# Kernel optimization log

Hardware: AMD Instinct MI355X
Metric: run time of the kernel (lower is better)

The kernel has to match this reference:

```python
"""Two layers of a hybrid autoregressive decoder trunk (causal everywhere).

Layer 0 (even): pre-RMSNorm -> one combined input projection whose columns are split between
  (A) a multi-scale causal pooling mixer (4 channel groups, trailing windows 2/4/8/16,
      mean minus identity, per-group linear map, per-channel scale) and
  (B) gated DeltaNet linear attention (4 heads of 128, short causal conv on q/k/v,
      per-head data-dependent decay, delta-rule update, chunked WY form + scan over chunks,
      gated per-head RMSNorm output);
  the two outputs are concatenated and mapped by one output projection.
Layer 1 (odd): pre-RMSNorm -> one combined input projection feeding
  (C) native sparse attention (16 query heads of 64, 4 GQA groups) with a compressed-block
      branch, a selected-block branch (top-k blocks gathered per token, shared per group) and
      a sliding-window branch, each with its own K/V, mixed by learned sigmoid gates; ALiBi
      distance penalties on every branch; one output projection.
Every layer then cross-attends (4 heads) into 256 memory tokens and applies a squared-ReLU MLP,
each a pre-RMSNorm residual sub-layer. A final RMSNorm closes the trunk.

Inputs:  x (BATCH, SEQ, D_MODEL), mem (BATCH, 256, D_MODEL), per-layer weights (stacked over layers).
Output:  (BATCH, SEQ, D_MODEL).
"""
import math
import jax
import jax.numpy as jnp
from jax import lax

D_MODEL = 1024
BATCH = 8
SEQ = 4096
DEPTH = 2

MEM_LEN = 256
EPS = 1e-6
NEG_INF = -1e30
FORCE_SCORE = 1e4

POOL_WIDTH = D_MODEL // 2
POOL_WINDOWS = (2, 4, 8, 16)
POOL_GROUPS = len(POOL_WINDOWS)
POOL_GROUP_DIM = POOL_WIDTH // POOL_GROUPS
DN_WIDTH = D_MODEL - POOL_WIDTH
DN_HEAD_DIM = 128
DN_HEADS = DN_WIDTH // DN_HEAD_DIM
DN_CONV = 4
DN_CHUNK = 64
A_SIZES = (POOL_WIDTH, DN_WIDTH, DN_WIDTH, DN_WIDTH, DN_WIDTH, DN_HEADS, DN_HEADS)
IN_A_COLS = POOL_WIDTH + 4 * DN_WIDTH + 2 * DN_HEADS

NSA_HEAD_DIM = 64
NSA_HEADS = D_MODEL // NSA_HEAD_DIM
NSA_GROUPS = 4
NSA_REP = NSA_HEADS // NSA_GROUPS
NSA_KV = NSA_GROUPS * NSA_HEAD_DIM
CMP_LEN = 32
CMP_STRIDE = 16
CMP_HIDDEN = 2 * NSA_HEAD_DIM
SLC_LEN = 64
SLC_TOP = 16
WINDOW = 512
NSA_QBLOCK = 32
C_SIZES = (D_MODEL, NSA_KV, NSA_KV, NSA_KV, NSA_KV, NSA_KV, NSA_KV, 3 * NSA_HEADS)
IN_C_COLS = D_MODEL + 6 * NSA_KV + 3 * NSA_HEADS

XA_HEADS = 4
XA_HEAD_DIM = D_MODEL // XA_HEADS
FF_DIM = 4 * D_MODEL

N_EVEN = (DEPTH + 1) // 2
N_ODD = DEPTH // 2


def rmsnorm(x, g):
    xf = x.astype(jnp.float32)
    y = xf * lax.rsqrt(jnp.mean(xf * xf, axis=-1, keepdims=True) + EPS)
    return (y * g.astype(jnp.float32)).astype(x.dtype)


def l2norm(x):
    return x * lax.rsqrt(jnp.sum(x * x, axis=-1, keepdims=True) + EPS)


def alibi_slopes(n_heads):
    h = jnp.arange(1, n_heads + 1, dtype=jnp.float32)
    return jnp.exp2(-8.0 * h / n_heads)


def split_cols(z, sizes):
    outs, start = [], 0
    for n in sizes:
        outs.append(z[..., start:start + n])
        start += n
    return outs


def causal_depthwise_conv(x, w):
    width, ch = w.shape
    return lax.conv_general_dilated(
        x, w[:, None, :].astype(x.dtype), window_strides=(1,), padding=[(width - 1, 0)],
        dimension_numbers=('NWC', 'WIO', 'NWC'), feature_group_count=ch)


def multiscale_pool(u, pool_w, pool_scale):
    b, s, _ = u.shape
    uf = u.astype(jnp.float32)
    pos1 = jnp.arange(1, s + 1, dtype=jnp.float32)[None, :, None]
    outs = []
    for gi, win in enumerate(POOL_WINDOWS):
        ug = uf[..., gi * POOL_GROUP_DIM:(gi + 1) * POOL_GROUP_DIM]
        csum = jnp.pad(jnp.cumsum(ug, axis=1), ((0, 0), (1, 0), (0, 0)))
        lower = jnp.pad(csum, ((0, 0), (win - 1, 0), (0, 0)))[:, :s]
        mean = (csum[:, 1:] - lower) / jnp.minimum(pos1, float(win))
        outs.append(mean - ug)
    y = jnp.stack(outs, axis=2)
    y = jnp.einsum('bsgc,gcd->bsgd', y, pool_w.astype(jnp.float32)).reshape(b, s, POOL_WIDTH)
    return (y * pool_scale.astype(jnp.float32)).astype(u.dtype)


def gated_delta_rule(q, k, v, beta, log_decay):
    b, h, s, dk = q.shape
    dv = v.shape[-1]
    c = DN_CHUNK
    n = s // c
    q = q * (dk ** -0.5)
    q, k, v = (a.reshape(b, h, n, c, a.shape[-1]) for a in (q, k, v))
    beta = beta.reshape(b, h, n, c)
    gc = jnp.cumsum(log_decay.reshape(b, h, n, c), axis=-1)
    causal = jnp.tril(jnp.ones((c, c), dtype=bool))
    strict = jnp.tril(jnp.ones((c, c), dtype=bool), -1)
    diff = gc[..., :, None] - gc[..., None, :]
    decay_mat = jnp.where(causal, jnp.exp(jnp.where(causal, diff, 0.0)), 0.0)
    kb = k * beta[..., None]
    a_low = jnp.where(strict, jnp.einsum('bhnid,bhnjd->bhnij', kb, k) * decay_mat, 0.0)
    eye = jnp.eye(c, dtype=jnp.float32)
    t_mat = lax.linalg.triangular_solve(eye + a_low, jnp.broadcast_to(eye, a_low.shape),
                                        left_side=True, lower=True, unit_diagonal=True)
    w_c = jnp.matmul(t_mat, kb * jnp.exp(gc)[..., None])
    u_c = jnp.matmul(t_mat, v * beta[..., None])
    attn = jnp.where(causal, jnp.einsum('bhnid,bhnjd->bhnij', q, k) * decay_mat, 0.0)

    def step(state, xs):
        q_i, k_i, w_i, u_i, attn_i, gc_i = xs
        v_new = u_i - jnp.matmul(w_i, state)
        o_i = jnp.matmul(q_i * jnp.exp(gc_i)[..., None], state) + jnp.matmul(attn_i, v_new)
        g_last = gc_i[..., -1]
        k_dec = k_i * jnp.exp(g_last[..., None] - gc_i)[..., None]
        state = state * jnp.exp(g_last)[..., None, None] + jnp.einsum('bhcd,bhce->bhde', k_dec, v_new)
        return state, o_i

    xs = tuple(jnp.moveaxis(a, 2, 0) for a in (q, k, w_c, u_c, attn, gc))
    state0 = jnp.zeros((b, h, dk, dv), jnp.float32)
    _, o = lax.scan(step, state0, xs)
    return jnp.moveaxis(o, 0, 2).reshape(b, h, s, dv)


def gated_deltanet(q, k, v, gate, beta_logit, alpha_logit, conv_w, a_log, dt_bias, o_norm):
    b, s, _ = q.shape
    f32 = jnp.float32
    qkv = jax.nn.silu(causal_depthwise_conv(jnp.concatenate([q, k, v], axis=-1), conv_w))
    qkv = jnp.transpose(qkv.astype(f32).reshape(b, s, 3, DN_HEADS, DN_HEAD_DIM), (2, 0, 3, 1, 4))
    qh, kh, vh = l2norm(qkv[0]), l2norm(qkv[1]), qkv[2]
    beta = jnp.transpose(jax.nn.sigmoid(beta_logit.astype(f32)), (0, 2, 1))
    log_decay = -jnp.exp(a_log.astype(f32)) * jax.nn.softplus(alpha_logit.astype(f32) + dt_bias.astype(f32))
    o = gated_delta_rule(qh, kh, vh, beta, jnp.transpose(log_decay, (0, 2, 1)))
    o = jnp.transpose(o, (0, 2, 1, 3))
    o = rmsnorm(o, o_norm) * jax.nn.silu(gate.astype(f32).reshape(b, s, DN_HEADS, DN_HEAD_DIM))
    return o.reshape(b, s, DN_WIDTH).astype(q.dtype)


def pool_delta_mixer(h, w_in, pool_w, pool_scale, conv_w, a_log, dt_bias, o_norm, w_out):
    z = h @ w_in
    u, q, k, v, gate, beta_l, alpha_l = split_cols(z, A_SIZES)
    y_pool = multiscale_pool(u, pool_w, pool_scale)
    y_dn = gated_deltanet(q, k, v, gate, beta_l, alpha_l, conv_w, a_log, dt_bias, o_norm)
    return jnp.concatenate([y_pool, y_dn], axis=-1) @ w_out


def compress_kv(kv, pe, w1, w2):
    b, s, g, d = kv.shape
    n_str = s // CMP_STRIDE
    per = CMP_LEN // CMP_STRIDE
    n_cmp = n_str - per + 1
    c = kv.reshape(b, n_str, CMP_STRIDE, g, d)
    blocks = jnp.concatenate([c[:, j:j + n_cmp] for j in range(per)], axis=2)
    blocks = blocks + pe[None, None, :, None, :].astype(kv.dtype)
    flat = jnp.transpose(blocks, (0, 1, 3, 2, 4)).reshape(b, n_cmp, g, CMP_LEN * d)
    return jax.nn.silu(flat @ w1) @ w2


def nsa_attention(q, kc, vc, ks, vs, kw, vw, gate_logit, pe_k, w1_k, w2_k, pe_v, w1_v, w2_v):
    b, s, _ = q.shape
    dt = q.dtype
    f32 = jnp.float32
    g_, r_, d_ = NSA_GROUPS, NSA_REP, NSA_HEAD_DIM
    qh = q.reshape(b, s, g_, r_, d_)
    ck = compress_kv(kc.reshape(b, s, g_, d_), pe_k, w1_k, w2_k)
    cv = compress_kv(vc.reshape(b, s, g_, d_), pe_v, w1_v, w2_v)
    n_cmp = ck.shape[1]
    n_slc = s // SLC_LEN
    top_n = min(SLC_TOP, n_slc)
    ks_b = jnp.transpose(ks.reshape(b, n_slc, SLC_LEN, g_, d_), (0, 3, 1, 2, 4))
    vs_b = jnp.transpose(vs.reshape(b, n_slc, SLC_LEN, g_, d_), (0, 3, 1, 2, 4))
    kw_p = jnp.pad(kw.reshape(b, s, g_, d_), ((0, 0), (WINDOW, 0), (0, 0), (0, 0)))
    vw_p = jnp.pad(vw.reshape(b, s, g_, d_), ((0, 0), (WINDOW, 0), (0, 0), (0, 0)))
    gates = jax.nn.sigmoid(gate_logit.astype(f32)).reshape(b, s, g_, r_, 3)
    slopes = alibi_slopes(NSA_HEADS).reshape(g_, r_)
    scale = d_ ** -0.5
    c_lo = jnp.arange(n_cmp) * CMP_STRIDE
    cmp_end = c_lo + CMP_LEN - 1
    s_lo = jnp.arange(n_slc) * SLC_LEN
    overlap = jnp.clip(jnp.minimum(c_lo[:, None] + CMP_LEN, s_lo[None, :] + SLC_LEN)
                       - jnp.maximum(c_lo[:, None], s_lo[None, :]), 0, None).astype(f32) / CMP_LEN
    blk = jnp.arange(n_slc)
    in_blk = jnp.arange(SLC_LEN)
    win_off = jnp.arange(WINDOW + NSA_QBLOCK)
    b_idx = jnp.arange(b)[:, None, None, None]
    g_idx = jnp.arange(g_)[None, :, None, None]

    def one_block(i):
        q0 = i * NSA_QBLOCK
        qb = lax.dynamic_slice_in_dim(qh, q0, NSA_QBLOCK, axis=1)
        t = q0 + jnp.arange(NSA_QBLOCK)
        dist_c = (t[:, None] - cmp_end[None, :]).astype(f32)
        ok_c = dist_c >= 0
        sc = jnp.einsum('bqgrd,bcgd->bgrqc', qb, ck).astype(f32) * scale
        sc = jnp.where(ok_c, sc - slopes[:, :, None, None] * dist_c, NEG_INF)
        p_cmp = jnp.where(jnp.any(ok_c, axis=-1)[:, None], jax.nn.softmax(sc, axis=-1), 0.0)
        o_cmp = jnp.einsum('bgrqc,bcgd->bqgrd', p_cmp.astype(dt), cv)
        imp = jnp.einsum('bgrqc,cn->bgqn', p_cmp, overlap)
        cur = t[:, None] // SLC_LEN
        forced = (blk[None, :] == 0) | (blk[None, :] == cur) | (blk[None, :] == cur - 1)
        causal_blk = blk[None, :] * SLC_LEN <= t[:, None]
        imp = jnp.where(forced, FORCE_SCORE, jnp.where(causal_blk, imp, -1.0))
        _, idx = lax.top_k(imp, top_n)
        kg = ks_b[b_idx, g_idx, idx]
        vg = vs_b[b_idx, g_idx, idx]
        dist_s = (t[None, None, :, None, None] - (idx[..., None] * SLC_LEN + in_blk)).astype(f32)
        ss = jnp.einsum('bqgrd,bgqnld->bgrqnl', qb, kg).astype(f32) * scale
        ss = jnp.where(dist_s[:, :, None] >= 0,
                       ss - slopes[None, :, :, None, None, None] * dist_s[:, :, None], NEG_INF)
        p_slc = jax.nn.softmax(ss.reshape(b, g_, r_, NSA_QBLOCK, -1), axis=-1).reshape(ss.shape)
        o_slc = jnp.einsum('bgrqnl,bgqnld->bqgrd', p_slc.astype(dt), vg)
        kwb = lax.dynamic_slice_in_dim(kw_p, q0, WINDOW + NSA_QBLOCK, axis=1)
        vwb = lax.dynamic_slice_in_dim(vw_p, q0, WINDOW + NSA_QBLOCK, axis=1)
        kpos = q0 - WINDOW + win_off
        dist_w = t[:, None] - kpos[None, :]
        ok_w = (dist_w >= 0) & (dist_w < WINDOW) & (kpos[None, :] >= 0)
        sw = jnp.einsum('bqgrd,bkgd->bgrqk', qb, kwb).astype(f32) * scale
        sw = jnp.where(ok_w, sw - slopes[:, :, None, None] * dist_w.astype(f32), NEG_INF)
        p_win = jax.nn.softmax(sw, axis=-1)
        o_win = jnp.einsum('bgrqk,bkgd->bqgrd', p_win.astype(dt), vwb)
        gb = lax.dynamic_slice_in_dim(gates, q0, NSA_QBLOCK, axis=1)
        o = gb[..., 0:1] * o_cmp + gb[..., 1:2] * o_slc + gb[..., 2:3] * o_win
        return o.reshape(b, NSA_QBLOCK, NSA_HEADS * d_).astype(dt)

    out = lax.map(one_block, jnp.arange(s // NSA_QBLOCK))
    return jnp.moveaxis(out, 0, 1).reshape(b, s, NSA_HEADS * d_)


def nsa_mixer(h, w_in, pe_k, w1_k, w2_k, pe_v, w1_v, w2_v, w_out):
    z = h @ w_in
    q, kc, vc, ks, vs, kw, vw, gl = split_cols(z, C_SIZES)
    return nsa_attention(q, kc, vc, ks, vs, kw, vw, gl, pe_k, w1_k, w2_k, pe_v, w1_v, w2_v) @ w_out


def memory_xattn(h, mem_h, wq, wk, wv, wo):
    b, s, _ = h.shape
    m = mem_h.shape[1]
    q = (h @ wq).reshape(b, s, XA_HEADS, XA_HEAD_DIM)
    k = (mem_h @ wk).reshape(b, m, XA_HEADS, XA_HEAD_DIM)
    v = (mem_h @ wv).reshape(b, m, XA_HEADS, XA_HEAD_DIM)
    sc = jnp.einsum('bshd,bmhd->bhsm', q, k).astype(jnp.float32) * (XA_HEAD_DIM ** -0.5)
    p = jax.nn.softmax(sc, axis=-1).astype(h.dtype)
    o = jnp.einsum('bhsm,bmhd->bshd', p, v).reshape(b, s, D_MODEL)
    return o @ wo


def squared_relu_mlp(h, w1, w2):
    return jnp.square(jax.nn.relu(h @ w1)) @ w2


def setup_inputs(seed: int = 0) -> dict:
    key = jax.random.key(seed)
    keys = iter(jax.random.split(key, 40))
    f32 = jnp.float32

    def dense(shape, fan_in):
        return jax.random.normal(next(keys), shape, f32) * (fan_in ** -0.5)

    def gain(shape):
        return 1.0 + 0.05 * jax.random.normal(next(keys), shape, f32)

    ne, no, dep = N_EVEN, N_ODD, DEPTH
    x = jax.random.normal(next(keys), (BATCH, SEQ, D_MODEL), f32)
    mem = jax.random.normal(next(keys), (BATCH, MEM_LEN, D_MODEL), f32)
    a_ln = gain((ne, D_MODEL))
    a_w_in = dense((ne, D_MODEL, IN_A_COLS), D_MODEL)
    a_pool_w = dense((ne, POOL_GROUPS, POOL_GROUP_DIM, POOL_GROUP_DIM), POOL_GROUP_DIM)
    a_pool_scale = gain((ne, POOL_WIDTH))
    a_conv_w = dense((ne, DN_CONV, 3 * DN_WIDTH), DN_CONV)
    a_a_log = jnp.log(jax.random.uniform(next(keys), (ne, DN_HEADS), f32, 1.0, 16.0))
    dt_init = jnp.exp(jax.random.uniform(next(keys), (ne, DN_HEADS), f32, math.log(1e-3), math.log(1e-1)))
    a_dt_bias = dt_init + jnp.log(-jnp.expm1(-dt_init))
    a_o_norm = gain((ne, DN_HEAD_DIM))
    a_w_out = dense((ne, D_MODEL, D_MODEL), D_MODEL)
    c_ln = gain((no, D_MODEL))
    c_w_in = dense((no, D_MODEL, IN_C_COLS), D_MODEL)
    c_pe_k = 0.1 * jax.random.normal(next(keys), (no, CMP_LEN, NSA_HEAD_DIM), f32)
    c_w1_k = dense((no, CMP_LEN * NSA_HEAD_DIM, CMP_HIDDEN), CMP_LEN * NSA_HEAD_DIM)
    c_w2_k = dense((no, CMP_HIDDEN, NSA_HEAD_DIM), CMP_HIDDEN)
    c_pe_v = 0.1 * jax.random.normal(next(keys), (no, CMP_LEN, NSA_HEAD_DIM), f32)
    c_w1_v = dense((no, CMP_LEN * NSA_HEAD_DIM, CMP_HIDDEN), CMP_LEN * NSA_HEAD_DIM)
    c_w2_v = dense((no, CMP_HIDDEN, NSA_HEAD_DIM), CMP_HIDDEN)
    c_w_out = dense((no, D_MODEL, D_MODEL), D_MODEL)
    xa_ln = gain((dep, D_MODEL))
    xa_mem_ln = gain((dep, D_MODEL))
    xa_wq = dense((dep, D_MODEL, D_MODEL), D_MODEL)
    xa_wk = dense((dep, D_MODEL, D_MODEL), D_MODEL)
    xa_wv = dense((dep, D_MODEL, D_MODEL), D_MODEL)
    xa_wo = dense((dep, D_MODEL, D_MODEL), D_MODEL)
    ff_ln = gain((dep, D_MODEL))
    ff_w1 = dense((dep, D_MODEL, FF_DIM), D_MODEL)
    ff_w2 = dense((dep, FF_DIM, D_MODEL), FF_DIM)
    final_ln = gain((D_MODEL,))
    return {'x': x, 'mem': mem,
            'a_ln': a_ln, 'a_w_in': a_w_in, 'a_pool_w': a_pool_w, 'a_pool_scale': a_pool_scale,
            'a_conv_w': a_conv_w, 'a_a_log': a_a_log, 'a_dt_bias': a_dt_bias, 'a_o_norm': a_o_norm,
            'a_w_out': a_w_out,
            'c_ln': c_ln, 'c_w_in': c_w_in, 'c_pe_k': c_pe_k, 'c_w1_k': c_w1_k, 'c_w2_k': c_w2_k,
            'c_pe_v': c_pe_v, 'c_w1_v': c_w1_v, 'c_w2_v': c_w2_v, 'c_w_out': c_w_out,
            'xa_ln': xa_ln, 'xa_mem_ln': xa_mem_ln, 'xa_wq': xa_wq, 'xa_wk': xa_wk, 'xa_wv': xa_wv,
            'xa_wo': xa_wo,
            'ff_ln': ff_ln, 'ff_w1': ff_w1, 'ff_w2': ff_w2, 'final_ln': final_ln}


def reference(x, mem,
              a_ln, a_w_in, a_pool_w, a_pool_scale, a_conv_w, a_a_log, a_dt_bias, a_o_norm, a_w_out,
              c_ln, c_w_in, c_pe_k, c_w1_k, c_w2_k, c_pe_v, c_w1_v, c_w2_v, c_w_out,
              xa_ln, xa_mem_ln, xa_wq, xa_wk, xa_wv, xa_wo,
              ff_ln, ff_w1, ff_w2, final_ln):
    for l in range(DEPTH):
        i = l // 2
        if l % 2 == 0:
            x = x + pool_delta_mixer(rmsnorm(x, a_ln[i]), a_w_in[i], a_pool_w[i], a_pool_scale[i],
                                     a_conv_w[i], a_a_log[i], a_dt_bias[i], a_o_norm[i], a_w_out[i])
        else:
            x = x + nsa_mixer(rmsnorm(x, c_ln[i]), c_w_in[i], c_pe_k[i], c_w1_k[i], c_w2_k[i],
                              c_pe_v[i], c_w1_v[i], c_w2_v[i], c_w_out[i])
        x = x + memory_xattn(rmsnorm(x, xa_ln[l]), rmsnorm(mem, xa_mem_ln[l]),
                             xa_wq[l], xa_wk[l], xa_wv[l], xa_wo[l])
        x = x + squared_relu_mlp(rmsnorm(x, ff_ln[l]), ff_w1[l], ff_w2[l])
    return rmsnorm(x, final_ln)
```

## Files before the change

kernel.hip:

```cpp
#include <hip/hip_runtime.h>
#include <hip/hip_cooperative_groups.h>
#include <cstdio>
#include <cstdint>
namespace cg = cooperative_groups;
namespace pg8 {
#define PG8_LAS __attribute__((address_space(3)))
typedef unsigned short bf16_t;
typedef short bf16x8 __attribute__((ext_vector_type(8)));
typedef float f32x4 __attribute__((ext_vector_type(4)));
typedef unsigned u32x4 __attribute__((ext_vector_type(4)));
constexpr int BM = 256, BK = 64, HALF = 128, HTB = HALF * BK * 2  , STAGE_BYTES = 8 * HTB, NXCD = 8, WGM = 8;

__host__ __device__ __forceinline__ int lds_byte(int r, int c) { const int st = (r >> 4) * 2 + (c >> 5), rr = r & 15, cc = c & 31, ob = rr * 64 + cc * 2; return st * 1024 + (ob ^ (((ob >> 9) & 1) << 5)); }
__host__ __device__ __forceinline__ void stage_rc(int b, int& R, int& C) { const int st = b / 1024, sb = b % 1024, swz = sb ^ (((sb >> 9) & 1) << 5); R = (st >> 1) * 16 + swz / 64; C = (st & 1) * 32 + (swz % 64) / 2; }
__host__ __device__ __forceinline__ int perm32(int rho) { const int n = rho >> 4, i = rho & 15; return 8 * (i >> 2) + 4 * n + (i & 3); }

struct Unit { int pm, pn, ui, kind; };
struct Gemm { const bf16_t* A; const bf16_t* Bt; int M, N, K; const bf16_t* A2 = nullptr; const bf16_t* Bt2 = nullptr; };

struct StaticOrder {
    int nM, nN, nwg, G, c;
    __host__ __device__ void init(int M, int N, int G_, int c_) { nM = M / BM; nN = N / BM; nwg = nM * nN; G = G_; c = c_; }
    __host__ __device__ bool next(int i, Unit& u) const {
        const long L = (long)i * G + c; if (L >= nwg) return false;
        int wgid = (int)L; { const int q = nwg / NXCD, r = nwg % NXCD, xcd = wgid % NXCD, off = wgid / NXCD; wgid = (xcd < r ? xcd * (q + 1) : r * (q + 1) + (xcd - r) * q) + off; }
        const int nig = WGM * nN, gid = wgid / nig, fm = gid * WGM, gsz = (nM - fm) < WGM ? (nM - fm) : WGM;
        u.pm = fm + ((wgid % nig) % gsz); u.pn = (wgid % nig) / gsz; u.ui = i; u.kind = 0; return true;
    }
    __device__ __forceinline__ void a_ready(const Unit&) const {}
    __device__ __forceinline__ void done(const Unit&) const {}
};
__device__ __forceinline__ unsigned cvt_pk_bf16(float lo, float hi) { unsigned r; asm volatile("v_cvt_pk_bf16_f32 %0, %1, %2" : "=v"(r) : "v"(lo), "v"(hi)); return r; }
typedef float f32x2 __attribute__((ext_vector_type(2)));
typedef float f32x2 __attribute__((ext_vector_type(2)));
template <class Epi, class Sched, bool ALIGN_EPI = false, bool SP2 = false>
__device__ __forceinline__ void gemm_phase(PG8_LAS unsigned char* lds, const Gemm g, const Sched& S, const Epi& E) {
    int tid_l = threadIdx.x; asm volatile("" : "+v"(tid_l));
    const int tid = tid_l, wid = __builtin_amdgcn_readfirstlane(tid >> 6), lane = tid & 63, wr = wid >> 2, wc = wid & 3, fr = lane & 15, fq = lane >> 4;
    const int K = g.K, nt = K / BK;
    unsigned voffA[2], voffB[2];
#pragma unroll
    for (int i = 0; i < 2; ++i) { int R, C; stage_rc(tid * 16 + i * 8192, R, C); const int Rb = Epi::PERM ? ((R & ~31) + perm32(R & 31)) : R;
        voffA[i] = (unsigned)(R * K + C) * 2u; voffB[i] = (unsigned)(Rb * K + C) * 2u; }
    const size_t kstep = (size_t)(BK * 2);
    const size_t hstep = (size_t)HALF * K * 2;
    const size_t tstep = 2 * hstep;
    const unsigned ldsw = (unsigned)wid * 1024u;
    const int aoff = lds_byte(wr * 64 + fr, fq * 8), boff = lds_byte(wc * 32 + fr, fq * 8);
#define PG8_SA(b, h) (((b) * 2 + (h)) * HTB)
#define PG8_SB(b, h) ((4 + (b) * 2 + (h)) * HTB)
#define PG8_STAGE(bufoff, gbase, voff) do { _Pragma("unroll") for (int _i = 0; _i < 2; ++_i) \
        __builtin_amdgcn_global_load_lds((const unsigned*)((const char*)(gbase) + (voff)[_i]), (PG8_LAS unsigned*)(lds + (bufoff) + ldsw + _i * 8192), 16, 0, 0); } while (0)
#define PG8_LDA(dst, b, h) do { _Pragma("unroll") for (int m = 0; m < 4; ++m) _Pragma("unroll") for (int k = 0; k < 2; ++k) dst[m][k] = *(const PG8_LAS bf16x8*)(lds + PG8_SA(b, h) + aoff + m * 2048 + k * 1024); } while (0)
#define PG8_LDB(dst, b, h) do { _Pragma("unroll") for (int n = 0; n < 2; ++n) _Pragma("unroll") for (int k = 0; k < 2; ++k) dst[n][k] = *(const PG8_LAS bf16x8*)(lds + PG8_SB(b, h) + boff + n * 2048 + k * 1024); } while (0)
#define PG8_MMA(ai, bj, At, Bt) do { __builtin_amdgcn_s_setprio(1); _Pragma("unroll") for (int m = 0; m < 4; ++m) _Pragma("unroll") for (int n = 0; n < 2; ++n) _Pragma("unroll") for (int k = 0; k < 2; ++k) \
        acc[ai][bj][m][n] = __builtin_amdgcn_mfma_f32_16x16x32_bf16(Bt[n][k], At[m][k], acc[ai][bj][m][n], 0, 0, 0); __builtin_amdgcn_s_setprio(0); } while (0)
#define PG8_WAIT_V(n) asm volatile("s_waitcnt vmcnt(" #n ")" ::: "memory")
#define PG8_WAIT_L(n) asm volatile("s_waitcnt lgkmcnt(" #n ")" ::: "memory")
#define PG8_BAR __builtin_amdgcn_s_barrier()
#define PG8_SCHED __builtin_amdgcn_sched_barrier(0)
    Unit cur, nxt; int ui = 0;
    if (!S.next(0, cur)) return;
    f32x4 acc[2][2][4][2];
#pragma unroll
    for (int a = 0; a < 2; ++a)
#pragma unroll
        for (int b = 0; b < 2; ++b)
#pragma unroll
            for (int m = 0; m < 4; ++m)
#pragma unroll
                for (int n = 0; n < 2; ++n) acc[a][b][m][n] = (f32x4){0.f, 0.f, 0.f, 0.f};
    bf16x8 At[4][2], B0[2][2], B1[2][2];
    const char* cA = (const char*)(cur.kind ? g.A2 : g.A) + (size_t)cur.pm * tstep; const char* cB = (const char*)(cur.kind ? g.Bt2 : g.Bt) + (size_t)cur.pn * tstep;
    S.a_ready(cur);
    if constexpr (SP2) {
        PG8_STAGE(PG8_SB(0, 0), cB, voffB); PG8_STAGE(PG8_SB(0, 1), cB + hstep, voffB); PG8_STAGE(PG8_SA(0, 0), cA, voffA); PG8_STAGE(PG8_SA(0, 1), cA + hstep, voffA);
        if (wr == 1) PG8_BAR;
        PG8_WAIT_V(2); PG8_BAR;
        PG8_STAGE(PG8_SB(1, 0), cB + kstep, voffB); PG8_STAGE(PG8_SA(1, 0), cA + kstep, voffA); PG8_STAGE(PG8_SB(1, 1), cB + hstep + kstep, voffB);
        PG8_WAIT_V(6); PG8_BAR;
    } else {
        PG8_STAGE(PG8_SB(0, 0), cB, voffB); PG8_STAGE(PG8_SA(0, 0), cA, voffA); PG8_STAGE(PG8_SB(0, 1), cB + hstep, voffB); PG8_STAGE(PG8_SA(0, 1), cA + hstep, voffA);
        if (wr == 1) PG8_BAR;
        PG8_WAIT_V(4); PG8_BAR;
        PG8_STAGE(PG8_SB(1, 0), cB + kstep, voffB); PG8_STAGE(PG8_SA(1, 0), cA + kstep, voffA); PG8_STAGE(PG8_SB(1, 1), cB + hstep + kstep, voffB);
        PG8_WAIT_V(6); PG8_BAR;
    }
    for (;;) {
        const bool has_next = S.next(ui + 1, nxt);
        const char* nA = has_next ? (const char*)(nxt.kind ? g.A2 : g.A) + (size_t)nxt.pm * tstep : cA; const char* nB = has_next ? (const char*)(nxt.kind ? g.Bt2 : g.Bt) + (size_t)nxt.pn * tstep : cB;
        for (int t = 0; t < nt; t += 2) {
            const bool last = (t == nt - 2);
            const char* a1 = cA + (size_t)(t + 1) * kstep;
            const char* a2 = last ? nA : cA + (size_t)(t + 2) * kstep; const char* b2 = last ? nB : cB + (size_t)(t + 2) * kstep;
            const char* a3 = a2 + kstep; const char* b3 = b2 + kstep;
            if (last && has_next) S.a_ready(nxt);
            if constexpr (SP2) {
            PG8_LDB(B0, 0, 0); PG8_LDB(B1, 0, 1); PG8_SCHED; PG8_LDA(At, 0, 0); PG8_STAGE(PG8_SA(1, 1), a1 + hstep, voffA);
            PG8_WAIT_V(8); PG8_WAIT_L(0); PG8_BAR; PG8_MMA(0, 0, At, B0); PG8_MMA(0, 1, At, B1); PG8_BAR; PG8_SCHED;
            PG8_LDA(At, 0, 1); PG8_STAGE(PG8_SB(0, 0), b2, voffB); PG8_STAGE(PG8_SB(0, 1), b2 + hstep, voffB); PG8_STAGE(PG8_SA(0, 0), a2, voffA);
            PG8_WAIT_V(8); PG8_WAIT_L(0); PG8_BAR; PG8_MMA(1, 0, At, B0); PG8_MMA(1, 1, At, B1); PG8_BAR; PG8_SCHED;
            PG8_LDB(B0, 1, 0); PG8_LDB(B1, 1, 1); PG8_SCHED; PG8_LDA(At, 1, 0); PG8_STAGE(PG8_SA(0, 1), a2 + hstep, voffA);
            PG8_WAIT_V(8); PG8_WAIT_L(0); PG8_BAR; PG8_MMA(0, 0, At, B0); PG8_MMA(0, 1, At, B1); PG8_BAR; PG8_SCHED;
            PG8_LDA(At, 1, 1); PG8_STAGE(PG8_SB(1, 0), b3, voffB); PG8_STAGE(PG8_SB(1, 1), b3 + hstep, voffB); PG8_STAGE(PG8_SA(1, 0), a3, voffA);
            PG8_WAIT_V(8); PG8_WAIT_L(0); PG8_BAR; PG8_MMA(1, 0, At, B0); PG8_MMA(1, 1, At, B1); PG8_BAR; PG8_SCHED;
            } else {
            PG8_LDB(B0, 0, 0); PG8_SCHED; PG8_LDA(At, 0, 0); PG8_STAGE(PG8_SA(1, 1), a1 + hstep, voffA);
            PG8_WAIT_L(8); PG8_BAR; PG8_WAIT_L(0); PG8_MMA(0, 0, At, B0); PG8_BAR; PG8_SCHED;
            PG8_LDB(B1, 0, 1); PG8_STAGE(PG8_SB(0, 0), b2, voffB);
            PG8_BAR; PG8_WAIT_L(0); PG8_MMA(0, 1, At, B1); PG8_BAR;
            PG8_LDA(At, 0, 1); PG8_STAGE(PG8_SA(0, 0), a2, voffA);
            PG8_BAR; PG8_WAIT_L(0); PG8_MMA(1, 0, At, B0); PG8_BAR; PG8_SCHED;
            PG8_STAGE(PG8_SB(0, 1), b2 + hstep, voffB);
            PG8_WAIT_V(6); PG8_BAR; PG8_MMA(1, 1, At, B1); PG8_BAR;
            PG8_LDB(B0, 1, 0); PG8_SCHED; PG8_LDA(At, 1, 0); PG8_STAGE(PG8_SA(0, 1), a2 + hstep, voffA);
            PG8_WAIT_L(8); PG8_BAR; PG8_WAIT_L(0); PG8_MMA(0, 0, At, B0); PG8_BAR; PG8_SCHED;
            PG8_LDB(B1, 1, 1); PG8_STAGE(PG8_SB(1, 0), b3, voffB);
            PG8_BAR; PG8_WAIT_L(0); PG8_MMA(0, 1, At, B1); PG8_BAR;
            PG8_LDA(At, 1, 1); PG8_STAGE(PG8_SA(1, 0), a3, voffA);
            PG8_BAR; PG8_WAIT_L(0); PG8_MMA(1, 0, At, B0); PG8_BAR; PG8_SCHED;
            PG8_STAGE(PG8_SB(1, 1), b3 + hstep, voffB);
            PG8_WAIT_V(6); PG8_BAR; PG8_MMA(1, 1, At, B1); PG8_BAR;
            }
        }
        if constexpr (ALIGN_EPI) { if (wr == 0) PG8_BAR; }
        if constexpr (!Epi::AFTER_DRAIN) { E(acc, cur, wr, wc, fr, fq); S.done(cur); }
        if (!has_next) break;
#pragma unroll
        for (int a = 0; a < 2; ++a)
#pragma unroll
            for (int b = 0; b < 2; ++b)
#pragma unroll
                for (int m = 0; m < 4; ++m)
#pragma unroll
                    for (int n = 0; n < 2; ++n) acc[a][b][m][n] = (f32x4){0.f, 0.f, 0.f, 0.f};
        cur = nxt; cA = nA; cB = nB; ++ui;
        if constexpr (ALIGN_EPI) { if (wr == 1) PG8_BAR; }
    }
    PG8_WAIT_V(0);
    if constexpr (!ALIGN_EPI) { if (wr == 0) PG8_BAR; }
    PG8_BAR;
    if constexpr (Epi::AFTER_DRAIN) { E.fused(acc, cur, wr, wc, fr, fq, lds, wid, lane); S.done(cur); }
#undef PG8_SA
#undef PG8_SB
#undef PG8_STAGE
#undef PG8_LDA
#undef PG8_LDB
#undef PG8_MMA
#undef PG8_WAIT_V
#undef PG8_WAIT_L
#undef PG8_BAR
#undef PG8_SCHED
}
}
namespace pg8 {
struct DualOrder {
    StaticOrder s1, s2; int G, c;
    __host__ __device__ void init(int M1, int N1, int M2, int N2, int G_, int c_) { s1.init(M1, N1, 1, 0); s2.init(M2, N2, 1, 0); G = G_; c = c_; }
    __host__ __device__ bool next(int i, Unit& u) const {
        const long L = (long)i * G + c; if (L >= s1.nwg + s2.nwg) return false;
        if (L < s1.nwg) { s1.next((int)L, u); u.kind = 0; } else { s2.next((int)(L - s1.nwg), u); u.kind = 1; }
        u.ui = i; return true;
    }
    __device__ __forceinline__ void a_ready(const Unit&) const {}
    __device__ __forceinline__ void done(const Unit&) const {}
};
__device__ __forceinline__ float row_rstd(const float* ss, int row) {
    const f32x4* p = (const f32x4*)(ss + (size_t)row * 16);
    const f32x4 a = p[0], b = p[1], c = p[2], d = p[3];
    const float s = (((a[0] + a[1]) + (a[2] + a[3])) + ((b[0] + b[1]) + (b[2] + b[3]))) + (((c[0] + c[1]) + (c[2] + c[3])) + ((d[0] + d[1]) + (d[2] + d[3])));
    return rsqrtf(s * (1.0f / 1024.0f) + 1e-6f);
}
__device__ __forceinline__ u32x4 pack8(f32x4 v0, f32x4 v1) { u32x4 w; w.x = cvt_pk_bf16(v0[0], v0[1]); w.y = cvt_pk_bf16(v0[2], v0[3]); w.z = cvt_pk_bf16(v1[0], v1[1]); w.w = cvt_pk_bf16(v1[2], v1[3]); return w; }

template <int ACT  > struct EpiBf {
    static constexpr bool PERM = true, AFTER_DRAIN = false;
    bf16_t* O; int ldc; const PG8_LAS float* rs; float mul;
    __device__ __forceinline__ void operator()(const f32x4 (&acc)[2][2][4][2], const Unit& u, int wr, int wc, int fr, int fq) const {
        const int row0 = u.pm * BM + wr * 64 + fr, col0 = u.pn * BM + wc * 32 + 8 * fq;
#pragma unroll
        for (int ai = 0; ai < 2; ++ai)
#pragma unroll
            for (int m = 0; m < 4; ++m) { const int row = row0 + ai * HALF + m * 16; const float sc = rs ? mul * rs[256 * u.ui + ai * HALF + wr * 64 + m * 16 + fr] : mul; bf16_t* rowp = O + (size_t)row * ldc + col0;
#pragma unroll
                for (int bj = 0; bj < 2; ++bj) { f32x4 v0 = acc[ai][bj][m][0] * sc, v1 = acc[ai][bj][m][1] * sc;
                    if (ACT == 1) {
#pragma unroll
                        for (int j = 0; j < 4; ++j) { const float a = fmaxf(v0[j], 0.f), b = fmaxf(v1[j], 0.f); v0[j] = a * a; v1[j] = b * b; } }
                    *(u32x4*)(rowp + bj * HALF) = pack8(v0, v1); } }
    }
};
struct EpiF32 {
    static constexpr bool PERM = true, AFTER_DRAIN = false;
    float* C; int ldc;
    __device__ __forceinline__ void operator()(const f32x4 (&acc)[2][2][4][2], const Unit& u, int wr, int wc, int fr, int fq) const {
        const int row0 = u.pm * BM + wr * 64 + fr, col0 = u.pn * BM + wc * 32 + 8 * fq;
#pragma unroll
        for (int ai = 0; ai < 2; ++ai)
#pragma unroll
            for (int m = 0; m < 4; ++m) { float* rowp = C + (size_t)(row0 + ai * HALF + m * 16) * ldc + col0;
#pragma unroll
                for (int bj = 0; bj < 2; ++bj) { *(f32x4*)(rowp + bj * HALF) = acc[ai][bj][m][0]; *(f32x4*)(rowp + bj * HALF + 4) = acc[ai][bj][m][1]; } }
    }
};
template <bool F32RES> struct EpiRes {
    static constexpr bool PERM = true, AFTER_DRAIN = false;
    bf16_t* xh; float* ssout; const float* r32;
    __device__ __forceinline__ void operator()(const f32x4 (&acc)[2][2][4][2], const Unit& u, int wr, int wc, int fr, int fq) const {
        const int row0 = u.pm * BM + wr * 64 + fr, col0 = u.pn * BM + wc * 32 + 8 * fq;
#pragma unroll
        for (int ai = 0; ai < 2; ++ai) {
            u32x4 pre[4][2]; f32x4 pf[4][2][2];
#pragma unroll
            for (int m = 0; m < 4; ++m)
#pragma unroll
                for (int bj = 0; bj < 2; ++bj) { const size_t off = (size_t)(row0 + ai * HALF + m * 16) * 1024 + col0 + bj * HALF;
                    if (F32RES) { pf[m][bj][0] = *(const f32x4*)(r32 + off); pf[m][bj][1] = *(const f32x4*)(r32 + off + 4); } else pre[m][bj] = *(const u32x4*)(xh + off); }
            asm volatile("" ::: "memory"); __builtin_amdgcn_sched_barrier(0);
#pragma unroll
            for (int m = 0; m < 4; ++m) { const int row = row0 + ai * HALF + m * 16; float q = 0.f;
#pragma unroll
                for (int bj = 0; bj < 2; ++bj) { const size_t off = (size_t)row * 1024 + col0 + bj * HALF; f32x4 r0, r1;
                    if (F32RES) { r0 = pf[m][bj][0]; r1 = pf[m][bj][1]; }
                    else { const u32x4 p = pre[m][bj];
                        r0 = (f32x4){__uint_as_float(p.x << 16), __uint_as_float(p.x & 0xffff0000u), __uint_as_float(p.y << 16), __uint_as_float(p.y & 0xffff0000u)};
                        r1 = (f32x4){__uint_as_float(p.z << 16), __uint_as_float(p.z & 0xffff0000u), __uint_as_float(p.w << 16), __uint_as_float(p.w & 0xffff0000u)}; }
                    const f32x4 v0 = acc[ai][bj][m][0] + r0, v1 = acc[ai][bj][m][1] + r1;
                    q += ((v0[0] * v0[0] + v0[1] * v0[1]) + (v0[2] * v0[2] + v0[3] * v0[3])) + ((v1[0] * v1[0] + v1[1] * v1[1]) + (v1[2] * v1[2] + v1[3] * v1[3]));
                    *(u32x4*)(xh + off) = pack8(v0, v1); }
                q += __shfl_xor(q, 16); q += __shfl_xor(q, 32);
                if (fq == 0) ssout[(size_t)row * 16 + u.pn * 4 + wc] = q; }
            asm volatile("" ::: "memory"); __builtin_amdgcn_sched_barrier(0); }
    }
};
struct EpiInA {
    static constexpr bool PERM = true, AFTER_DRAIN = false;
    bf16_t* z; float* ba; const PG8_LAS float* rs;
    __device__ __forceinline__ void operator()(const f32x4 (&acc)[2][2][4][2], const Unit& u, int wr, int wc, int fr, int fq) const {
        const int row0 = u.pm * BM + wr * 64 + fr, col0 = u.pn * BM + wc * 32 + 8 * fq;
#pragma unroll
        for (int ai = 0; ai < 2; ++ai)
#pragma unroll
            for (int m = 0; m < 4; ++m) { const int row = row0 + ai * HALF + m * 16; const float sc = rs[256 * u.ui + ai * HALF + wr * 64 + m * 16 + fr];
                if (u.pn < 10) { bf16_t* rowp = z + (size_t)row * 2560 + col0;
#pragma unroll
                    for (int bj = 0; bj < 2; ++bj) *(u32x4*)(rowp + bj * HALF) = pack8(acc[ai][bj][m][0] * sc, acc[ai][bj][m][1] * sc);
                } else if (wc == 0 && fq == 0) { *(f32x4*)(ba + (size_t)row * 8) = acc[ai][0][m][0] * sc; *(f32x4*)(ba + (size_t)row * 8 + 4) = acc[ai][0][m][1] * sc; } }
    }
};
struct EpiInC {
    static constexpr bool PERM = true, AFTER_DRAIN = false;
    bf16_t* q; bf16_t* kv; float* gates; const PG8_LAS float* rs;
    __device__ __forceinline__ void operator()(const f32x4 (&acc)[2][2][4][2], const Unit& u, int wr, int wc, int fr, int fq) const {
        const int row0 = u.pm * BM + wr * 64 + fr, col0 = u.pn * BM + wc * 32 + 8 * fq;
#pragma unroll
        for (int ai = 0; ai < 2; ++ai)
#pragma unroll
            for (int m = 0; m < 4; ++m) { const int row = row0 + ai * HALF + m * 16; const float sc = rs[256 * u.ui + ai * HALF + wr * 64 + m * 16 + fr];
                if (u.pn < 4) { bf16_t* rowp = q + (size_t)row * 1024 + col0;
#pragma unroll
                    for (int bj = 0; bj < 2; ++bj) *(u32x4*)(rowp + bj * HALF) = pack8(acc[ai][bj][m][0] * sc, acc[ai][bj][m][1] * sc);
                } else if (u.pn < 10) { const int b = row >> 12, s = row & 4095;
#pragma unroll
                    for (int bj = 0; bj < 2; ++bj) { const int cp = col0 + bj * HALF - 1024, kind = cp >> 8, g = (cp >> 6) & 3, d = cp & 63;
                        *(u32x4*)(kv + (size_t)kind * ((size_t)32768 * 256) + ((size_t)((b * 4 + g) * 4096 + s)) * 64 + d) = pack8(acc[ai][bj][m][0] * sc, acc[ai][bj][m][1] * sc); }
                } else { const int cl = wc * 32 + 8 * fq; if (cl < 48) { *(f32x4*)(gates + (size_t)row * 48 + cl) = acc[ai][0][m][0] * sc; *(f32x4*)(gates + (size_t)row * 48 + cl + 4) = acc[ai][0][m][1] * sc; } } }
    }
};
template <class E0, class E1> struct EpiDual {
    static constexpr bool PERM = true, AFTER_DRAIN = false;
    E0 e0; E1 e1;
    __device__ __forceinline__ void operator()(const f32x4 (&acc)[2][2][4][2], const Unit& u, int wr, int wc, int fr, int fq) const { if (u.kind) e1(acc, u, wr, wc, fr, fq); else e0(acc, u, wr, wc, fr, fq); }
};
}
#define LAS __attribute__((address_space(3)))
typedef unsigned short bf16;
typedef float f32x4 __attribute__((ext_vector_type(4)));
typedef unsigned v4u __attribute__((ext_vector_type(4)));
typedef unsigned v2u __attribute__((ext_vector_type(2)));
typedef short bf16x8 __attribute__((ext_vector_type(8)));
typedef float f32x16 __attribute__((ext_vector_type(16)));
typedef short v4i16 __attribute__((ext_vector_type(4)));
typedef float f32x2_t __attribute__((ext_vector_type(2))); typedef __bf16 bf16x2_t __attribute__((ext_vector_type(2)));
__device__ __forceinline__ unsigned cvtpk(float lo, float hi) { f32x2_t v = {lo, hi}; bf16x2_t b = __builtin_convertvector(v, bf16x2_t); return __builtin_bit_cast(unsigned, b); }

constexpr int NWAVES = 8, NTHR = 512;
constexpr int T = 32768, SEQ = 4096, DM = 1024, FF = 4096;
constexpr int LDS_BYTES = 147456;
constexpr float EPS = 1e-6f;

enum { I_X = 0, I_MEM, I_A_LN, I_A_WIN, I_A_POOLW, I_A_POOLS, I_A_CONV, I_A_ALOG, I_A_DTB, I_A_ONORM, I_A_WOUT,
       I_C_LN, I_C_WIN, I_C_PEK, I_C_W1K, I_C_W2K, I_C_PEV, I_C_W1V, I_C_W2V, I_C_WOUT,
       I_XA_LN, I_XA_MLN, I_XA_WQ, I_XA_WK, I_XA_WV, I_XA_WO, I_FF_LN, I_FF_W1, I_FF_W2, I_FLN, N_IN };

constexpr size_t MiB = (size_t)1 << 20;
constexpr size_t WS_AIN = 0, WS_AOUT = 6 * MiB, WS_CIN = 8 * MiB, WS_COUT = 14 * MiB, WS_XQ = 16 * MiB, WS_XKV = 20 * MiB, WS_XO = 28 * MiB;
constexpr size_t WS_F1 = 32 * MiB, WS_F2 = 48 * MiB, WS_CMPK = 64 * MiB, WS_CMPV = 64 * MiB + 512 * 1024, WS_CBIAS = 65 * MiB;
constexpr size_t WS_MEMH = 66 * MiB, WS_MEMKV = 74 * MiB, WS_SS = 90 * MiB, WS_BA = 92 * MiB, WS_GATES = 93 * MiB, WS_CK = 99 * MiB, WS_CV = 100 * MiB;
constexpr size_t WS_P01K = 101 * MiB, WS_P01V = 109 * MiB, WS_POOLW = 117 * MiB;
constexpr size_t WS_Z = 120 * MiB, WS_Y = 280 * MiB, WS_QXA = 344 * MiB, WS_XH = 408 * MiB, WS_HMID = 120 * MiB, WS_END = 489 * MiB;
constexpr size_t KV_KIND = (size_t)T * 256;

struct Params { const float* in[N_IN]; float* out; unsigned char* ws; int ph_lo, ph_hi; };

__device__ __forceinline__ float bf2f(unsigned v) { return __uint_as_float(v << 16); }
__device__ __forceinline__ unsigned f2bf(float f) { unsigned u = __float_as_uint(f); return (u + 0x7fffu + ((u >> 16) & 1u)) >> 16; }
__device__ __forceinline__ unsigned pk2(float lo, float hi) { return f2bf(lo) | (f2bf(hi) << 16); }
__device__ __forceinline__ float wave_sum(float v) {
#pragma unroll
    for (int o = 1; o < 64; o <<= 1) v += __shfl_xor(v, o);
    return v;
}
__device__ __forceinline__ float wave_max(float v) {
#pragma unroll
    for (int o = 1; o < 64; o <<= 1) v = fmaxf(v, __shfl_xor(v, o));
    return v;
}
__device__ __forceinline__ float silu_f(float x) { return x / (1.f + __expf(-x)); }
__device__ __forceinline__ float sigmoid_f(float x) { return 1.f / (1.f + __expf(-x)); }
#define LDS_WAIT() asm volatile("s_waitcnt lgkmcnt(0)" ::: "memory")

__device__ __forceinline__ void transpose_item(const float* W, int K, int N, int ld, const float* gain, bf16* WT, int row_off, LAS float* scr, int item, int lane) {
    const int nblk = N / 32, kb = item / nblk, nb = item % nblk, k0 = 64 * kb, n0 = 32 * nb;
#pragma unroll
    for (int i = 0; i < 8; ++i) { const int kk = 8 * i + (lane >> 3), nn = (lane & 7) * 4; f32x4 v = *(const f32x4*)(W + (size_t)(k0 + kk) * ld + n0 + nn); if (gain) v = v * gain[k0 + kk];
        scr[kk * 33 + nn] = v.x; scr[kk * 33 + nn + 1] = v.y; scr[kk * 33 + nn + 2] = v.z; scr[kk * 33 + nn + 3] = v.w; }
    LDS_WAIT();
    const int c = lane & 7;
#pragma unroll
    for (int j = 0; j < 4; ++j) { const int n = (lane >> 3) + 8 * j; const LAS float* s = scr + (8 * c) * 33 + n;
        v4u o; o.x = pk2(s[0 * 33], s[1 * 33]); o.y = pk2(s[2 * 33], s[3 * 33]); o.z = pk2(s[4 * 33], s[5 * 33]); o.w = pk2(s[6 * 33], s[7 * 33]);
        *(v4u*)(WT + (size_t)(row_off + n0 + n) * K + k0 + 8 * c) = o; }
    LDS_WAIT();
}
#define TJOB(W_, K_, N_, LD_, G_, WT_, RO_) { const int ni_ = ((K_) / 64) * ((N_) / 32); if (r < ni_) { transpose_item((W_), (K_), (N_), (LD_), (G_), (WT_), (RO_), scr, r, lane); continue; } r -= ni_; }

__device__ __forceinline__ void phase_prologue(const Params& P, LAS unsigned char* lds) {
    int tid_l = threadIdx.x; asm volatile("" : "+v"(tid_l)); const int tid = tid_l, lane = tid & 63, wave = tid >> 6;
    const int gw = blockIdx.x * NWAVES + wave, NGW = gridDim.x * NWAVES;
    unsigned char* ws = P.ws;
    LAS float* scr = (LAS float*)(lds + wave * 16384);
    constexpr int NITEMS = 1280 + 512 + 1280 + 512 + 4 * 512 + 512 + 2048 + 2048 + 4 * 64;
    for (int it = gw; it < NITEMS; it += NGW) {
        int r = it;
        TJOB(P.in[I_A_WIN], 1024, 2560, 2568, P.in[I_A_LN], (bf16*)(ws + WS_AIN), 0)
        TJOB(P.in[I_A_WOUT], 1024, 1024, 1024, nullptr, (bf16*)(ws + WS_AOUT), 0)
        TJOB(P.in[I_C_WIN], 1024, 2560, 2608, P.in[I_C_LN], (bf16*)(ws + WS_CIN), 0)
        TJOB(P.in[I_XA_WQ], 1024, 1024, 1024, P.in[I_XA_LN], (bf16*)(ws + WS_XQ), 0)
        TJOB(P.in[I_XA_WK], 1024, 1024, 1024, P.in[I_XA_MLN], (bf16*)(ws + WS_XKV), 0)
        TJOB(P.in[I_XA_WV], 1024, 1024, 1024, P.in[I_XA_MLN], (bf16*)(ws + WS_XKV), 1024)
        TJOB(P.in[I_XA_WK] + 1048576, 1024, 1024, 1024, P.in[I_XA_MLN] + 1024, (bf16*)(ws + WS_XKV) + 2097152, 0)
        TJOB(P.in[I_XA_WV] + 1048576, 1024, 1024, 1024, P.in[I_XA_MLN] + 1024, (bf16*)(ws + WS_XKV) + 2097152, 1024)
        TJOB(P.in[I_XA_WO], 1024, 1024, 1024, nullptr, (bf16*)(ws + WS_XO), 0)
        TJOB(P.in[I_FF_W1], 1024, 4096, 4096, P.in[I_FF_LN], (bf16*)(ws + WS_F1), 0)
        TJOB(P.in[I_FF_W2], 4096, 1024, 1024, nullptr, (bf16*)(ws + WS_F2), 0)
        TJOB(P.in[I_C_W1K], 1024, 128, 128, nullptr, (bf16*)(ws + WS_CMPK), 0)
        TJOB(P.in[I_C_W1K] + 131072, 1024, 128, 128, nullptr, (bf16*)(ws + WS_CMPK), 128)
        TJOB(P.in[I_C_W1V], 1024, 128, 128, nullptr, (bf16*)(ws + WS_CMPV), 0)
        TJOB(P.in[I_C_W1V] + 131072, 1024, 128, 128, nullptr, (bf16*)(ws + WS_CMPV), 128)
    }
    const int gt = blockIdx.x * NTHR + tid, NGT = gridDim.x * NTHR;
    for (int i = gt; i < 256 * 1024; i += NGT) { const int k = i >> 8, j = i & 255;
        { float v = 0.f; if (j < 8) v = P.in[I_A_LN][k] * P.in[I_A_WIN][(size_t)k * 2568 + 2560 + j]; ((bf16*)(ws + WS_AIN))[(size_t)(2560 + j) * 1024 + k] = (bf16)f2bf(v); }
        { float v = 0.f; if (j < 48) v = P.in[I_C_LN][k] * P.in[I_C_WIN][(size_t)k * 2608 + 2560 + j]; ((bf16*)(ws + WS_CIN))[(size_t)(2560 + j) * 1024 + k] = (bf16)f2bf(v); } }
    for (int i = gt; i < 4 * 128 * 128; i += NGT) { const int g = i >> 14, d = (i >> 7) & 127, c = i & 127; ((bf16*)(ws + WS_POOLW))[i] = (bf16)f2bf(P.in[I_A_POOLW][(size_t)g * 16384 + c * 128 + d] * P.in[I_A_POOLS][g * 128 + d]); }
    if (gw < 256) { const int n = gw & 127; const float* pe = gw < 128 ? P.in[I_C_PEK] : P.in[I_C_PEV]; const float* w1 = gw < 128 ? P.in[I_C_W1K] : P.in[I_C_W1V];
        float s = 0.f;
#pragma unroll 8
        for (int j = 0; j < 32; ++j) { const int i = lane + 64 * j; s += pe[i] * w1[(size_t)i * 128 + n]; }
        s = wave_sum(s); if (lane == 0) ((float*)(ws + WS_CBIAS))[gw] = s; }
    { bf16* xh = (bf16*)(ws + WS_XH); float* ss = (float*)(ws + WS_SS);
      for (int m = gw; m < T; m += NGW) { const f32x4* xr = (const f32x4*)(P.in[I_X] + (size_t)m * DM) + lane; f32x4 v[4]; float s = 0.f;
#pragma unroll
          for (int j = 0; j < 4; ++j) { v[j] = xr[64 * j]; s += (v[j].x * v[j].x + v[j].y * v[j].y) + (v[j].z * v[j].z + v[j].w * v[j].w); }
          s = wave_sum(s);
          v2u* o8 = (v2u*)(xh + (size_t)m * DM) + lane;
#pragma unroll
          for (int j = 0; j < 4; ++j) { v2u w; w.x = pk2(v[j].x, v[j].y); w.y = pk2(v[j].z, v[j].w); o8[64 * j] = w; }
          if (lane < 16) ss[(size_t)m * 16 + lane] = lane == 0 ? s : 0.f; } }
    { bf16* mh = (bf16*)(ws + WS_MEMH);
      for (int m = gw; m < 2048; m += NGW) { const f32x4* xr = (const f32x4*)(P.in[I_MEM] + (size_t)m * DM) + lane; f32x4 v[4]; float s = 0.f;
#pragma unroll
          for (int j = 0; j < 4; ++j) { v[j] = xr[64 * j]; s += (v[j].x * v[j].x + v[j].y * v[j].y) + (v[j].z * v[j].z + v[j].w * v[j].w); }
          const float rs = rsqrtf(wave_sum(s) * (1.f / DM) + EPS);
          v2u* o8 = (v2u*)(mh + (size_t)m * DM) + lane;
#pragma unroll
          for (int j = 0; j < 4; ++j) { v2u w; w.x = pk2(v[j].x * rs, v[j].y * rs); w.y = pk2(v[j].z * rs, v[j].w * rs); o8[64 * j] = w; } } }
}

__device__ __forceinline__ void phase_conv_late(const Params& P, LAS unsigned char* lds, int gw, int NGW) {
    const int tid = threadIdx.x, lane = tid & 63, wave = tid >> 6; unsigned char* ws = P.ws;
    LAS float* scr = (LAS float*)(lds + wave * 16384);
    constexpr int NITEMS = 512 + 512 + 512 + 2048 + 2048;
    for (int it = gw; it < NITEMS; it += NGW) {
        int r = it;
        TJOB(P.in[I_C_WOUT], 1024, 1024, 1024, nullptr, (bf16*)(ws + WS_COUT), 0)
        TJOB(P.in[I_XA_WQ] + 1048576, 1024, 1024, 1024, P.in[I_XA_LN] + 1024, (bf16*)(ws + WS_XQ) + 1048576, 0)
        TJOB(P.in[I_XA_WO] + 1048576, 1024, 1024, 1024, nullptr, (bf16*)(ws + WS_XO) + 1048576, 0)
        TJOB(P.in[I_FF_W1] + 4194304, 1024, 4096, 4096, P.in[I_FF_LN] + 1024, (bf16*)(ws + WS_F1) + 4194304, 0)
        TJOB(P.in[I_FF_W2] + 4194304, 4096, 1024, 1024, nullptr, (bf16*)(ws + WS_F2) + 4194304, 0)
    }
}
__device__ __forceinline__ void phase_final(const Params& P) {
    const int tid = threadIdx.x, lane = tid & 63, wave = tid >> 6;
    const int gw = blockIdx.x * NWAVES + wave, NGW = gridDim.x * NWAVES;
    const float* ss = (const float*)(P.ws + WS_SS); const bf16* xh = (const bf16*)(P.ws + WS_XH);
    for (int m = gw; m < T; m += NGW) { f32x4* orow = (f32x4*)(P.out + (size_t)m * DM); const f32x4* gr = (const f32x4*)P.in[I_FLN];
        const float rs = pg8::row_rstd(ss, m);
#pragma unroll
        for (int j = 0; j < 2; ++j) { const v4u p = *(const v4u*)(xh + (size_t)m * DM + (j * 64 + lane) * 8); const f32x4 g0 = gr[(j * 64 + lane) * 2], g1 = gr[(j * 64 + lane) * 2 + 1];
            orow[(j * 64 + lane) * 2] = (f32x4){bf2f(p.x & 0xffff) * rs * g0.x, bf2f(p.x >> 16) * rs * g0.y, bf2f(p.y & 0xffff) * rs * g0.z, bf2f(p.y >> 16) * rs * g0.w};
            orow[(j * 64 + lane) * 2 + 1] = (f32x4){bf2f(p.z & 0xffff) * rs * g1.x, bf2f(p.z >> 16) * rs * g1.y, bf2f(p.w & 0xffff) * rs * g1.z, bf2f(p.w >> 16) * rs * g1.w}; } }
}
__device__ __forceinline__ void phase_pool(const Params& P, LAS unsigned char* lds) {
    int tid_l = threadIdx.x; asm volatile("" : "+v"(tid_l)); const int tid = tid_l, lane = tid & 63, wave = tid >> 6; const int g = blockIdx.x & 3, win = 2 << g;
    const bf16* z = (const bf16*)(P.ws + WS_Z); bf16* y = (bf16*)(P.ws + WS_Y);
    LAS unsigned short* ur = (LAS unsigned short*)lds;
    LAS unsigned char* yp = lds + 20480;
    const int nt = wave & 3, mt = wave >> 2, q = lane & 31, h = lane >> 5;
    bf16x8 bfr[8];
    { const bf16* bt = (const bf16*)(P.ws + WS_POOLW) + (size_t)g * 16384 + (size_t)(nt * 32 + q) * 128 + 8 * h;
#pragma unroll
      for (int ks = 0; ks < 8; ++ks) bfr[ks] = *(const bf16x8*)(bt + 16 * ks); }
    v4u pre[3];
#define POOL_LOAD(it_) { const int t0_ = ((it_) >> 2) * 64, s0_ = t0_ & (SEQ - 1); _Pragma("unroll") for (int j = 0; j < 3; ++j) { const int p = tid + 512 * j, row = p >> 4, pc = p & 15; pre[j] = (v4u){0u, 0u, 0u, 0u}; \
        if (p < 79 * 16 && s0_ + row - 15 >= 0) pre[j] = *(const v4u*)(z + (size_t)(t0_ + row - 15) * 2560 + g * 128 + pc * 8); } }
    int it = blockIdx.x; if (it < 2048) POOL_LOAD(it)
    for (; it < 2048; it += gridDim.x) { const int t0 = (it >> 2) * 64, s0 = t0 & (SEQ - 1);
#pragma unroll
        for (int j = 0; j < 3; ++j) { const int p = tid + 512 * j; if (p < 79 * 16) *(LAS v4u*)(lds + (p >> 4) * 256 + (p & 15) * 16) = pre[j]; }
        __syncthreads();
        if (it + (int)gridDim.x < 2048) POOL_LOAD(it + (int)gridDim.x)
        { const int c = tid & 127, tq = tid >> 7; float sum = 0.f;
          for (int j = 1; j < win; ++j) sum += bf2f(ur[(tq * 16 + 15 - j) * 128 + c]);
#pragma unroll 4
          for (int i = 0; i < 16; ++i) { const int tl = tq * 16 + i, s = s0 + tl; const float u = bf2f(ur[(tl + 15) * 128 + c]); sum += u;
              const float cnt = (float)((s + 1 < win) ? s + 1 : win);
              *(LAS unsigned short*)(yp + tl * 272 + c * 2) = (unsigned short)f2bf(sum / cnt - u);
              sum -= bf2f(ur[(tl + 16 - win) * 128 + c]); } }
        __syncthreads();
        { f32x16 acc;
#pragma unroll
          for (int r = 0; r < 16; ++r) acc[r] = 0.f;
          LAS const unsigned char* ap = yp + (mt * 32 + q) * 272 + h * 16;
#pragma unroll
          for (int ks = 0; ks < 8; ++ks) acc = __builtin_amdgcn_mfma_f32_32x32x16_bf16(bfr[ks], *(const LAS bf16x8*)(ap + ks * 32), acc, 0, 0, 0);
          bf16* yo = y + (size_t)(t0 + mt * 32 + q) * DM + g * 128 + nt * 32 + 4 * h;
#pragma unroll
          for (int a = 0; a < 4; ++a) { v2u w; w.x = cvtpk(acc[4 * a], acc[4 * a + 1]); w.y = cvtpk(acc[4 * a + 2], acc[4 * a + 3]); *(v2u*)(yo + 8 * a) = w; } }
    }
#undef POOL_LOAD
    __syncthreads();
}
__device__ __forceinline__ void dn_naive_item(const Params& P, LAS unsigned char* lds, int item) {
    int tid_l = threadIdx.x; asm volatile("" : "+v"(tid_l)); const int tid = tid_l, lane = tid & 63, wave = tid >> 6; const int b = item >> 2, h = item & 3;
    const bf16* z = (const bf16*)(P.ws + WS_Z); bf16* y = (bf16*)(P.ws + WS_Y); const float* ba = (const float*)(P.ws + WS_BA);
    LAS float* qs = (LAS float*)lds; LAS float* ks = qs + 8192; LAS float* vs = ks + 8192; LAS float* ot = vs + 8192; LAS float* bet = ot + 8192; LAS float* egs = bet + 64;
    const float* cw = P.in[I_A_CONV];
    const float a_exp = __expf(P.in[I_A_ALOG][h]), dtb = P.in[I_A_DTB][h];
    float Sreg[32];
#pragma unroll
    for (int i = 0; i < 32; ++i) Sreg[i] = 0.f;
    const int kq = tid & 3, dv = tid >> 2;
    for (int n = 0; n < 64; ++n) {
        const int sb = n * 64; const size_t rb = (size_t)b * SEQ;
        for (int idx = tid; idx < 64 * 384; idx += NTHR) { const int tl = idx / 384, cc = idx % 384, part = cc >> 7, d = cc & 127; const int ch = part * 512 + h * 128 + d, s = sb + tl; float a = 0.f;
#pragma unroll
            for (int kk = 0; kk < 4; ++kk) { const int sp = s - 3 + kk; if (sp >= 0) a += cw[kk * 1536 + ch] * bf2f(z[(rb + sp) * 2560 + 512 + ch]); }
            qs[part * 8192 + tl * 128 + d] = silu_f(a); }
        if (tid < 64) { const size_t t = rb + sb + tid; const float bl = ba[t * 8 + h], al = ba[t * 8 + 4 + h] + dtb; const float sp = al > 20.f ? al : log1pf(__expf(al));
            bet[tid] = sigmoid_f(bl); egs[tid] = __expf(-a_exp * sp); }
        __syncthreads();
        for (int r = wave * 16; r < wave * 16 + 16; ++r) { LAS float* row = qs + (r >> 6) * 8192 + (r & 63) * 128; const float a = row[lane], c2 = row[lane + 64];
            const float sc = rsqrtf(wave_sum(a * a + c2 * c2) + EPS); row[lane] = a * sc; row[lane + 64] = c2 * sc; }
        __syncthreads();
        for (int tl = 0; tl < 64; ++tl) {
            float kr[32], kS = 0.f;
#pragma unroll
            for (int i = 0; i < 8; ++i) { const f32x4 v = *(const LAS f32x4*)(ks + tl * 128 + kq * 32 + 4 * i); kr[4 * i] = v.x; kr[4 * i + 1] = v.y; kr[4 * i + 2] = v.z; kr[4 * i + 3] = v.w; }
#pragma unroll
            for (int i = 0; i < 32; ++i) kS += kr[i] * Sreg[i];
            kS += __shfl_xor(kS, 1); kS += __shfl_xor(kS, 2);
            const float e = egs[tl], cf = bet[tl] * (vs[tl * 128 + dv] - e * kS);
            float o = 0.f;
#pragma unroll
            for (int i = 0; i < 8; ++i) { const f32x4 qv = *(const LAS f32x4*)(qs + tl * 128 + kq * 32 + 4 * i);
                Sreg[4 * i] = e * Sreg[4 * i] + kr[4 * i] * cf; Sreg[4 * i + 1] = e * Sreg[4 * i + 1] + kr[4 * i + 1] * cf; Sreg[4 * i + 2] = e * Sreg[4 * i + 2] + kr[4 * i + 2] * cf; Sreg[4 * i + 3] = e * Sreg[4 * i + 3] + kr[4 * i + 3] * cf;
                o += (qv.x * Sreg[4 * i] + qv.y * Sreg[4 * i + 1]) + (qv.z * Sreg[4 * i + 2] + qv.w * Sreg[4 * i + 3]); }
            o += __shfl_xor(o, 1); o += __shfl_xor(o, 2);
            if (kq == 0) ot[tl * 128 + dv] = o * 0.08838834764831845f;
        }
        __syncthreads();
        for (int tl = wave * 8; tl < wave * 8 + 8; ++tl) { const float a = ot[tl * 128 + lane], c2 = ot[tl * 128 + lane + 64]; const float rs = rsqrtf(wave_sum(a * a + c2 * c2) * (1.f / 128.f) + EPS);
            const size_t t = rb + sb + tl; const float g0 = bf2f(z[t * 2560 + 2048 + h * 128 + lane]), g1 = bf2f(z[t * 2560 + 2048 + h * 128 + lane + 64]);
            y[t * DM + 512 + h * 128 + lane] = (bf16)f2bf(a * rs * P.in[I_A_ONORM][lane] * silu_f(g0));
            y[t * DM + 512 + h * 128 + lane + 64] = (bf16)f2bf(c2 * rs * P.in[I_A_ONORM][lane + 64] * silu_f(g1)); }
        __syncthreads();
    }
}

__device__ __forceinline__ void phase_xatt_naive(const Params& P, LAS unsigned char* lds, int l) {
    int tid_l = threadIdx.x; asm volatile("" : "+v"(tid_l)); const int tid = tid_l, lane = tid & 63, wave = tid >> 6;
    const int gw = blockIdx.x * NWAVES + wave, NGW = gridDim.x * NWAVES;
    const bf16* qx = (const bf16*)(P.ws + WS_QXA); const bf16* kv = (const bf16*)(P.ws + WS_MEMKV) + (size_t)l * 2048 * 2048; bf16* y = (bf16*)(P.ws + WS_Y);
    LAS float* qf = (LAS float*)(lds + wave * 8192); LAS float* pw = qf + 1024;
    for (int t = gw; t < T; t += NGW) { const int b = t >> 12;
        { const v4u a = *(const v4u*)(qx + (size_t)t * DM + lane * 16), c = *(const v4u*)(qx + (size_t)t * DM + lane * 16 + 8); LAS float* d = qf + lane * 16;
          d[0] = bf2f(a.x & 0xffff); d[1] = bf2f(a.x >> 16); d[2] = bf2f(a.y & 0xffff); d[3] = bf2f(a.y >> 16); d[4] = bf2f(a.z & 0xffff); d[5] = bf2f(a.z >> 16); d[6] = bf2f(a.w & 0xffff); d[7] = bf2f(a.w >> 16);
          d[8] = bf2f(c.x & 0xffff); d[9] = bf2f(c.x >> 16); d[10] = bf2f(c.y & 0xffff); d[11] = bf2f(c.y >> 16); d[12] = bf2f(c.z & 0xffff); d[13] = bf2f(c.z >> 16); d[14] = bf2f(c.w & 0xffff); d[15] = bf2f(c.w >> 16); }
        LDS_WAIT();
        for (int hh = 0; hh < 4; ++hh) { float sc[4];
#pragma unroll
            for (int i = 0; i < 4; ++i) { const bf16* kr = kv + (size_t)(b * 256 + lane + 64 * i) * 2048 + hh * 256; float s = 0.f;
                for (int c8 = 0; c8 < 32; ++c8) { const v4u kk = *(const v4u*)(kr + c8 * 8); const f32x4 q0 = *(const LAS f32x4*)(qf + hh * 256 + c8 * 8), q1 = *(const LAS f32x4*)(qf + hh * 256 + c8 * 8 + 4);
                    s += (q0.x * bf2f(kk.x & 0xffff) + q0.y * bf2f(kk.x >> 16)) + (q0.z * bf2f(kk.y & 0xffff) + q0.w * bf2f(kk.y >> 16)) + (q1.x * bf2f(kk.z & 0xffff) + q1.y * bf2f(kk.z >> 16)) + (q1.z * bf2f(kk.w & 0xffff) + q1.w * bf2f(kk.w >> 16)); }
                sc[i] = s * 0.0625f; }
            const float mx = wave_max(fmaxf(fmaxf(sc[0], sc[1]), fmaxf(sc[2], sc[3])));
            float ps = 0.f;
#pragma unroll
            for (int i = 0; i < 4; ++i) { sc[i] = __expf(sc[i] - mx); ps += sc[i]; }
            const float inv = 1.f / wave_sum(ps);
#pragma unroll
            for (int i = 0; i < 4; ++i) pw[lane + 64 * i] = sc[i] * inv;
            LDS_WAIT();
            float o0 = 0.f, o1 = 0.f, o2 = 0.f, o3 = 0.f; const bf16* vb = kv + (size_t)(b * 256) * 2048 + 1024 + hh * 256 + lane * 4;
            for (int j = 0; j < 256; ++j) { const v2u vv = *(const v2u*)(vb + (size_t)j * 2048); const float p = pw[j];
                o0 += p * bf2f(vv.x & 0xffff); o1 += p * bf2f(vv.x >> 16); o2 += p * bf2f(vv.y & 0xffff); o3 += p * bf2f(vv.y >> 16); }
            v2u w; w.x = pk2(o0, o1); w.y = pk2(o2, o3); *(v2u*)(y + (size_t)t * DM + hh * 256 + lane * 4) = w;
            LDS_WAIT();
        }
    }
}

__device__ __forceinline__ void cmpfin_bg(const Params& P, LAS unsigned char* lds, int kvs, int bg) {
    const int tid = threadIdx.x, lane = tid & 63, wave = tid >> 6;
    const float* p01 = (const float*)(P.ws + (kvs ? WS_P01V : WS_P01K)) + (size_t)bg * 256 * 256; const float* bias = (const float*)(P.ws + WS_CBIAS) + kvs * 128; const float* w2 = P.in[kvs ? I_C_W2V : I_C_W2K];
    bf16* outp = (bf16*)(P.ws + (kvs ? WS_CV : WS_CK)) + (size_t)bg * 256 * 64;
    LAS float* hb = (LAS float*)(lds + wave * 1024);
    unsigned w2p[64];
#pragma unroll
    for (int j = 0; j < 64; ++j) w2p[j] = pk2(w2[(2 * j) * 64 + lane], w2[(2 * j + 1) * 64 + lane]);
    for (int c = wave; c < 255; c += NWAVES) {
#pragma unroll
        for (int i = 0; i < 2; ++i) { const int j = lane + 64 * i; hb[j] = silu_f(p01[(size_t)c * 256 + j] + p01[(size_t)(c + 1) * 256 + 128 + j] + bias[j]); }
        LDS_WAIT();
        float o0 = 0.f, o1 = 0.f;
#pragma unroll
        for (int j = 0; j < 128; j += 4) { if ((j & 31) == 0) __builtin_amdgcn_sched_barrier(0); const f32x4 hv = *(const LAS f32x4*)(hb + j); const unsigned wa = w2p[j >> 1], wb = w2p[(j >> 1) + 1];
            o0 += hv.x * bf2f(wa & 0xffff) + hv.z * bf2f(wb & 0xffff); o1 += hv.y * __uint_as_float(wa & 0xffff0000u) + hv.w * __uint_as_float(wb & 0xffff0000u); }
        outp[(size_t)c * 64 + lane] = (bf16)f2bf(o0 + o1);
        LDS_WAIT();
    }
}
__device__ __forceinline__ void dot4(const bf16* kr, const LAS float* qf, float (&s)[4]) {
    s[0] = s[1] = s[2] = s[3] = 0.f;
#pragma unroll
    for (int c8 = 0; c8 < 8; ++c8) { const v4u kk = *(const v4u*)(kr + c8 * 8);
        const float k0 = bf2f(kk.x & 0xffff), k1 = bf2f(kk.x >> 16), k2 = bf2f(kk.y & 0xffff), k3 = bf2f(kk.y >> 16), k4 = bf2f(kk.z & 0xffff), k5 = bf2f(kk.z >> 16), k6 = bf2f(kk.w & 0xffff), k7 = bf2f(kk.w >> 16);
#pragma unroll
        for (int r = 0; r < 4; ++r) { const f32x4 q0 = *(const LAS f32x4*)(qf + r * 64 + c8 * 8), q1 = *(const LAS f32x4*)(qf + r * 64 + c8 * 8 + 4);
            s[r] += ((q0.x * k0 + q0.y * k1) + (q0.z * k2 + q0.w * k3)) + ((q1.x * k4 + q1.y * k5) + (q1.z * k6 + q1.w * k7)); } }
}
__device__ __forceinline__ void phase_nsa_naive(const Params& P, LAS unsigned char* lds) {
    int tid_l = threadIdx.x; asm volatile("" : "+v"(tid_l)); const int tid = tid_l, lane = tid & 63, wave = tid >> 6;
    const int gw = blockIdx.x * NWAVES + wave, NGW = gridDim.x * NWAVES;
    const bf16* qb = (const bf16*)(P.ws + WS_Z); const bf16* kvb = qb + (size_t)T * 1024;
    const bf16* ck = (const bf16*)(P.ws + WS_CK); const bf16* cv = (const bf16*)(P.ws + WS_CV);
    const float* gates = (const float*)(P.ws + WS_GATES); bf16* y = (bf16*)(P.ws + WS_Y);
    LAS float* qf = (LAS float*)(lds + wave * 8192); LAS float* pc = qf + 256; LAS float* ps = pc + 1024;
    for (int it = gw; it < 4 * T; it += NGW) {
        const int t = it & 4095, g = (it >> 12) & 3, b = it >> 14; const size_t tg = (size_t)b * SEQ + t; const int bg = b * 4 + g;
        float slope[4];
#pragma unroll
        for (int r = 0; r < 4; ++r) slope[r] = exp2f(-0.5f * (float)(g * 4 + r + 1));
#pragma unroll
        for (int r = 0; r < 4; ++r) qf[r * 64 + lane] = bf2f(qb[tg * 1024 + g * 256 + r * 64 + lane]);
        LDS_WAIT();
        const int ncv = t >= 31 ? ((t - 31) >> 4) + 1 : 0;
#pragma unroll 1
        for (int cc = 0; cc < 4; ++cc) { const int c = lane + 64 * cc; float s[4] = {0.f, 0.f, 0.f, 0.f};
            if (cc * 64 < ncv) dot4(ck + ((size_t)bg * 256 + c) * 64, qf, s);
#pragma unroll
            for (int r = 0; r < 4; ++r) pc[r * 256 + c] = c < ncv ? s[r] * 0.125f - slope[r] * (float)(t - (16 * c + 31)) : -INFINITY; }
        LDS_WAIT();
#pragma unroll 1
        for (int r = 0; r < 4; ++r) { float v0 = pc[r * 256 + lane], v1 = pc[r * 256 + lane + 64], v2 = pc[r * 256 + lane + 128], v3 = pc[r * 256 + lane + 192];
            const float mx = wave_max(fmaxf(fmaxf(v0, v1), fmaxf(v2, v3)));
            v0 = lane < ncv ? __expf(v0 - mx) : 0.f; v1 = lane + 64 < ncv ? __expf(v1 - mx) : 0.f; v2 = lane + 128 < ncv ? __expf(v2 - mx) : 0.f; v3 = lane + 192 < ncv ? __expf(v3 - mx) : 0.f;
            const float sm = wave_sum((v0 + v1) + (v2 + v3)); const float inv = ncv > 0 ? 1.f / sm : 0.f;
            pc[r * 256 + lane] = v0 * inv; pc[r * 256 + lane + 64] = v1 * inv; pc[r * 256 + lane + 128] = v2 * inv; pc[r * 256 + lane + 192] = v3 * inv; }
        LDS_WAIT();
        float osum[4];
        { float ocmp[4] = {0.f, 0.f, 0.f, 0.f};
          const bf16* cvp = cv + (size_t)bg * 256 * 64 + lane;
#pragma unroll 2
          for (int c = 0; c < ncv; ++c) { const float v = bf2f(cvp[c * 64]);
#pragma unroll
              for (int r = 0; r < 4; ++r) ocmp[r] += pc[r * 256 + c] * v; }
#pragma unroll
          for (int r = 0; r < 4; ++r) osum[r] = sigmoid_f(gates[tg * 48 + (g * 4 + r) * 3]) * ocmp[r]; }
        unsigned long long mask;
        { const int n = lane, cur = t >> 6; float imp = 0.f;
#pragma unroll
          for (int r = 0; r < 4; ++r) { const f32x4 v = *(const LAS f32x4*)(pc + r * 256 + 4 * n); imp += v.x + v.y + v.z + 0.5f * v.w; if (n > 0) imp += 0.5f * pc[r * 256 + 4 * n - 1]; }
          const bool forced = (n == 0) || (n == cur) || (n == cur - 1);
          const float val = forced ? 1e4f : (n <= cur ? imp : -1.f);
          int rank = 0;
#pragma unroll 4
          for (int m = 0; m < 64; ++m) { const float vm = __shfl(val, m); rank += (vm > val || (vm == val && m < n)) ? 1 : 0; }
          mask = __ballot(rank < 16 && n <= cur); }
#pragma unroll 1
        for (int br = 0; br < 2; ++br) {
            const bf16* kp = kvb + (size_t)(br == 0 ? 2 : 4) * KV_KIND + (size_t)bg * SEQ * 64; const bf16* vp = kvb + (size_t)(br == 0 ? 3 : 5) * KV_KIND + (size_t)bg * SEQ * 64;
            float m_[4] = {-INFINITY, -INFINITY, -INFINITY, -INFINITY}, l_[4] = {0.f, 0.f, 0.f, 0.f}, acc[4] = {0.f, 0.f, 0.f, 0.f};
            const int jlo = br == 0 ? 0 : (t >= 511 ? t - 511 : 0);
            unsigned long long todo = br == 0 ? mask : 0ull; int j0 = jlo & ~63;
#pragma unroll 1
            for (;;) {
                if (br == 0) { if (!todo) break; j0 = (__ffsll((long long)todo) - 1) * 64; todo &= todo - 1; } else { if (j0 > t) break; }
                const int j = j0 + lane; const bool valid = j >= jlo && j <= t;
                float s[4]; dot4(kp + (size_t)j * 64, qf, s);
#pragma unroll
                for (int r = 0; r < 4; ++r) { const float sv = valid ? s[r] * 0.125f - slope[r] * (float)(t - j) : -INFINITY; const float mn = fmaxf(m_[r], wave_max(sv));
                    const float p = valid ? __expf(sv - mn) : 0.f; const float f = __expf(m_[r] - mn); l_[r] = l_[r] * f + wave_sum(p); acc[r] *= f; m_[r] = mn; ps[r * 64 + lane] = p; }
                LDS_WAIT();
                const bf16* vr = vp + (size_t)j0 * 64 + lane;
#pragma unroll 2
                for (int jj = 0; jj < 64; jj += 4) { const float v0 = bf2f(vr[jj * 64]), v1 = bf2f(vr[(jj + 1) * 64]), v2 = bf2f(vr[(jj + 2) * 64]), v3 = bf2f(vr[(jj + 3) * 64]);
#pragma unroll
                    for (int r = 0; r < 4; ++r) { const f32x4 pv = *(const LAS f32x4*)(ps + r * 64 + jj); acc[r] += (pv.x * v0 + pv.y * v1) + (pv.z * v2 + pv.w * v3); } }
                LDS_WAIT();
                if (br == 1) j0 += 64;
            }
#pragma unroll
            for (int r = 0; r < 4; ++r) osum[r] += sigmoid_f(gates[tg * 48 + (g * 4 + r) * 3 + 1 + br]) * (acc[r] / l_[r]);
        }
#pragma unroll
        for (int r = 0; r < 4; ++r) y[tg * DM + g * 256 + r * 64 + lane] = (bf16)f2bf(osum[r]);
        LDS_WAIT();
    }
}
constexpr int NSA_KB = 0, NSA_VB = 18432, NSA_IMPA = 34816, NSA_IMPB = 51200, NSA_MASK = 67584, NSA_UNI = 68096;
constexpr float LOG2E_F = 1.4426950408889634f;

__device__ __forceinline__ float quad_sum(float x) {
    x += __int_as_float(__builtin_amdgcn_update_dpp(0, __float_as_int(x), 0xB1, 0xF, 0xF, true));
    x += __int_as_float(__builtin_amdgcn_update_dpp(0, __float_as_int(x), 0x4E, 0xF, 0xF, true));
    return x;
}
__device__ __forceinline__ void nsa_qk(f32x16& p0, f32x16& p1, LAS const unsigned char* kb, const bf16x8 (&qf)[4], int q, int h) {
#pragma unroll
    for (int r = 0; r < 16; ++r) { p0[r] = 0.f; p1[r] = 0.f; }
#pragma unroll
    for (int ks = 0; ks < 4; ++ks) { const bf16x8 a0 = *(const LAS bf16x8*)(kb + q * 144 + ks * 32 + h * 16), a1 = *(const LAS bf16x8*)(kb + (q + 32) * 144 + ks * 32 + h * 16);
        p0 = __builtin_amdgcn_mfma_f32_32x32x16_bf16(a0, qf[ks], p0, 0, 0, 0); p1 = __builtin_amdgcn_mfma_f32_32x32x16_bf16(a1, qf[ks], p1, 0, 0, 0); }
}
template <bool CHECK> __device__ __forceinline__ void nsa_bias(f32x16& p0, f32x16& p1, float basef, float slopeK, float cst, float klo, float khi, int h) {
    const float C = 0.125f * LOG2E_F; const float i0 = basef + 4.f * (float)h; const float t0v = fmaf(slopeK, i0, cst);
#pragma unroll
    for (int r = 0; r < 16; ++r) { const float off = (float)((r & 3) + 8 * (r >> 2));
        float v0 = fmaf(p0[r], C, fmaf(slopeK, off, t0v)), v1 = fmaf(p1[r], C, fmaf(slopeK, off + 32.f, t0v));
        if (CHECK) { const float x0 = i0 + off, x1 = i0 + off + 32.f; v0 = (x0 >= klo && x0 <= khi) ? v0 : -INFINITY; v1 = (x1 >= klo && x1 <= khi) ? v1 : -INFINITY; }
        p0[r] = v0; p1[r] = v1; }
}
__device__ __forceinline__ float nsa_rowmax(const f32x16& p0, const f32x16& p1) {
    float a = fmaxf(p0[0], p1[0]);
#pragma unroll
    for (int r = 1; r < 16; ++r) a = fmaxf(a, fmaxf(p0[r], p1[r]));
    return fmaxf(a, __shfl_xor(a, 32));
}
__device__ __forceinline__ void nsa_pv(f32x16 (&o)[2], const f32x16& p0, const f32x16& p1, LAS const unsigned char* vb, int lane, int h) {
    bf16x8 pk[4];
#pragma unroll
    for (int s = 0; s < 4; ++s) { v4u w;
        if (s < 2) { w.x = cvtpk(p0[8 * s + 0], p0[8 * s + 1]); w.y = cvtpk(p0[8 * s + 2], p0[8 * s + 3]); w.z = cvtpk(p0[8 * s + 4], p0[8 * s + 5]); w.w = cvtpk(p0[8 * s + 6], p0[8 * s + 7]); }
        else { w.x = cvtpk(p1[8 * (s - 2) + 0], p1[8 * (s - 2) + 1]); w.y = cvtpk(p1[8 * (s - 2) + 2], p1[8 * (s - 2) + 3]); w.z = cvtpk(p1[8 * (s - 2) + 4], p1[8 * (s - 2) + 5]); w.w = cvtpk(p1[8 * (s - 2) + 6], p1[8 * (s - 2) + 7]); }
        pk[s] = __builtin_bit_cast(bf16x8, w); }
    LAS const unsigned char* vp = vb + (4 * h + ((lane & 15) >> 2)) * 64 + ((lane >> 4) & 1) * 32 + (lane & 3) * 8;
#pragma unroll
    for (int dt = 0; dt < 2; ++dt)
#pragma unroll
        for (int s = 0; s < 4; ++s) { const v4i16 lo = __builtin_amdgcn_ds_read_tr16_b64_v4i16((LAS v4i16*)(vp + dt * 4096 + s * 1024)), hi = __builtin_amdgcn_ds_read_tr16_b64_v4i16((LAS v4i16*)(vp + dt * 4096 + s * 1024 + 512));
            const bf16x8 a = (bf16x8){lo[0], lo[1], lo[2], lo[3], hi[0], hi[1], hi[2], hi[3]};
            o[dt] = __builtin_amdgcn_mfma_f32_32x32x16_bf16(a, pk[s], o[dt], 0, 0, 0); }
}
__device__ __forceinline__ void nsa_online(f32x16& p0, f32x16& p1, float& m, float& l, f32x16 (&o)[2]) {
    const float mx = nsa_rowmax(p0, p1), mn = fmaxf(m, mx), mu = (mn == -INFINITY) ? 0.f : mn; const float f = __builtin_amdgcn_exp2f(m - mu);
    float sum = 0.f;
#pragma unroll
    for (int r = 0; r < 16; ++r) { p0[r] = __builtin_amdgcn_exp2f(p0[r] - mu); p1[r] = __builtin_amdgcn_exp2f(p1[r] - mu); sum += p0[r] + p1[r]; }
    l = l * f + sum; m = mn;
    if (__any(f != 1.f)) {
#pragma unroll
        for (int r = 0; r < 16; ++r) { o[0][r] *= f; o[1][r] *= f; } }
}

typedef float f2v __attribute__((ext_vector_type(2)));
__device__ __forceinline__ void nsa_fast(f32x16& p0, f32x16& p1, const f32x16& bo0, const f32x16& bo1, float t0v, float& m, float& l, f32x16 (&o)[2]) {
    const float C = 0.125f * LOG2E_F; const f2v C2 = {C, C};
#pragma unroll
    for (int k = 0; k < 8; ++k) { f2v a = {p0[2 * k], p0[2 * k + 1]}, b = {p1[2 * k], p1[2 * k + 1]}; const f2v ba = {bo0[2 * k], bo0[2 * k + 1]}, bb = {bo1[2 * k], bo1[2 * k + 1]};
        a = a * C2 + ba; b = b * C2 + bb; p0[2 * k] = a.x; p0[2 * k + 1] = a.y; p1[2 * k] = b.x; p1[2 * k + 1] = b.y; }
    float mx = __builtin_fmaxf(p0[0], p1[0]);
#pragma unroll
    for (int r = 1; r < 16; ++r) mx = __builtin_fmaxf(__builtin_fmaxf(mx, p0[r]), p1[r]);
    mx += t0v; mx = __builtin_fmaxf(mx, __shfl_xor(mx, 32));
    const float mn = __builtin_fmaxf(m, mx), mu = (mn == -INFINITY) ? 0.f : mn; const float f = __builtin_amdgcn_exp2f(m - mu), d = mu - t0v; const f2v d2 = {d, d};
    f2v s2 = {0.f, 0.f};
#pragma unroll
    for (int k = 0; k < 8; ++k) { f2v a = {p0[2 * k], p0[2 * k + 1]}, b = {p1[2 * k], p1[2 * k + 1]}; a = a - d2; b = b - d2;
        a.x = __builtin_amdgcn_exp2f(a.x); a.y = __builtin_amdgcn_exp2f(a.y); b.x = __builtin_amdgcn_exp2f(b.x); b.y = __builtin_amdgcn_exp2f(b.y);
        s2 = s2 + a; s2 = s2 + b; p0[2 * k] = a.x; p0[2 * k + 1] = a.y; p1[2 * k] = b.x; p1[2 * k + 1] = b.y; }
    l = l * f + (s2.x + s2.y); m = mn;
    if (__any(f != 1.f)) {
#pragma unroll
        for (int r = 0; r < 16; ++r) { o[0][r] *= f; o[1][r] *= f; } }
}
__device__ __forceinline__ void nsa_item(const Params& P, LAS unsigned char* lds, int bg, int tile) {
    int tid_l = threadIdx.x; asm volatile("" : "+v"(tid_l)); const int tid = tid_l, lane = tid & 63, wave = tid >> 6, q = lane & 31, h = lane >> 5;
    const int b = bg >> 2, g = bg & 3, t0 = tile * 64, cur = tile;
    const int tl = 8 * wave + (q >> 2), t = t0 + tl, r = q & 3; const size_t tg = (size_t)b * SEQ + t;
    const bf16* qb = (const bf16*)(P.ws + WS_Z); const bf16* kvb = qb + (size_t)T * 1024;
    const bf16* ckp = (const bf16*)(P.ws + WS_CK) + (size_t)bg * 256 * 64; const bf16* cvp = (const bf16*)(P.ws + WS_CV) + (size_t)bg * 256 * 64;
    const bf16* ksp = kvb + 2 * KV_KIND + (size_t)bg * SEQ * 64; const bf16* vsp = kvb + 3 * KV_KIND + (size_t)bg * SEQ * 64;
    const bf16* kwp = kvb + 4 * KV_KIND + (size_t)bg * SEQ * 64; const bf16* vwp = kvb + 5 * KV_KIND + (size_t)bg * SEQ * 64;
    const float* gp = (const float*)(P.ws + WS_GATES) + tg * 48 + (g * 4 + r) * 3;
    LAS float* impA = (LAS float*)(lds + NSA_IMPA); LAS float* impB = (LAS float*)(lds + NSA_IMPB);
    LAS unsigned long long* masks = (LAS unsigned long long*)(lds + NSA_MASK); LAS unsigned long long* uni = (LAS unsigned long long*)(lds + NSA_UNI);
    const int srow = tid >> 3, spc = tid & 7; const unsigned koff = srow * 144 + spc * 16, voff = (spc >> 2) * 4096 + srow * 64 + (spc & 3) * 16; const size_t goff = (size_t)srow * 64 + spc * 8;
    const float slope2 = exp2f(-0.5f * (float)(g * 4 + r + 1)) * LOG2E_F; const float tf = (float)t;
    bf16x8 qf[4];
#pragma unroll
    for (int ks = 0; ks < 4; ++ks) qf[ks] = *(const bf16x8*)(qb + tg * 1024 + g * 256 + r * 64 + 16 * ks + 8 * h);
    { const v4u z4 = {0u, 0u, 0u, 0u};
#pragma unroll
      for (int i = 0; i < 4; ++i) *(LAS v4u*)(lds + NSA_IMPA + (tid * 4 + i) * 16) = z4; }
    if (tid < 8) uni[tid] = 0ull;
    v4u kreg, vreg;
#define KBUF(i) (lds + NSA_KB + (i) * 9216)
#define VBUF(i) (lds + NSA_VB + (i) * 8192)
    f32x16 osum[2], o[2], p0, p1, bo0, bo1;
    const int nct = (((t0 + 32) >> 4) >> 6) + 1;
    const float cmaxf = t >= 31 ? (float)((t - 31) >> 4) : -1.f; const float cstc = slope2 * (31.f - tf), slopec = 16.f * slope2;
    float m1 = -INFINITY, l1 = 0.f;
    kreg = *(const v4u*)(ckp + (size_t)(nct - 1) * 4096 + goff); *(LAS v4u*)(KBUF(0) + koff) = kreg; __syncthreads();
#pragma unroll 1
    for (int i = 0; i < nct; ++i) { const int ct = nct - 1 - i;
        if (i + 1 < nct) kreg = *(const v4u*)(ckp + (size_t)(ct - 1) * 4096 + goff);
        nsa_qk(p0, p1, KBUF(i & 1), qf, q, h); nsa_bias<true>(p0, p1, (float)(ct * 64), slopec, cstc, 0.f, cmaxf, h);
        { const float mx = nsa_rowmax(p0, p1), mn = fmaxf(m1, mx), mu = (mn == -INFINITY) ? 0.f : mn; float sum = 0.f;
#pragma unroll
          for (int rr = 0; rr < 16; ++rr) sum += __builtin_amdgcn_exp2f(p0[rr] - mu) + __builtin_amdgcn_exp2f(p1[rr] - mu);
          l1 = l1 * __builtin_amdgcn_exp2f(m1 - mu) + sum; m1 = mn; }
        if (i + 1 < nct) *(LAS v4u*)(KBUF((i + 1) & 1) + koff) = kreg;
        __syncthreads(); }
    l1 += __shfl_xor(l1, 32);
    const float inv1 = l1 > 0.f ? 1.f / l1 : 0.f, mu1 = (m1 == -INFINITY) ? 0.f : m1;
#pragma unroll
    for (int rr = 0; rr < 16; ++rr) { o[0][rr] = 0.f; o[1][rr] = 0.f; }
    kreg = *(const v4u*)(ckp + (size_t)(nct - 1) * 4096 + goff); vreg = *(const v4u*)(cvp + (size_t)(nct - 1) * 4096 + goff);
    *(LAS v4u*)(KBUF(0) + koff) = kreg; *(LAS v4u*)(VBUF(0) + voff) = vreg; __syncthreads();
#pragma unroll 1
    for (int i = 0; i < nct; ++i) { const int ct = nct - 1 - i;
        if (i + 1 < nct) { kreg = *(const v4u*)(ckp + (size_t)(ct - 1) * 4096 + goff); vreg = *(const v4u*)(cvp + (size_t)(ct - 1) * 4096 + goff); }
        nsa_qk(p0, p1, KBUF(i & 1), qf, q, h); nsa_bias<true>(p0, p1, (float)(ct * 64), slopec, cstc, 0.f, cmaxf, h);
#pragma unroll
        for (int rr = 0; rr < 16; ++rr) { p0[rr] = __builtin_amdgcn_exp2f(p0[rr] - mu1) * inv1; p1[rr] = __builtin_amdgcn_exp2f(p1[rr] - mu1) * inv1; }
#pragma unroll
        for (int a = 0; a < 4; ++a) {
            float A0 = quad_sum(p0[4 * a] + p0[4 * a + 1] + p0[4 * a + 2] + 0.5f * p0[4 * a + 3]), B0 = quad_sum(0.5f * p0[4 * a + 3]);
            float A1 = quad_sum(p1[4 * a] + p1[4 * a + 1] + p1[4 * a + 2] + 0.5f * p1[4 * a + 3]), B1 = quad_sum(0.5f * p1[4 * a + 3]);
            if (r == 0) { const int n0 = 16 * ct + 2 * a + h, n1 = n0 + 8; impA[tl * 64 + n0] = A0; impA[tl * 64 + n1] = A1; impB[tl * 64 + n0 + 1] = B0; if (n1 < 63) impB[tl * 64 + n1 + 1] = B1; } }
        nsa_pv(o, p0, p1, VBUF(i & 1), lane, h);
        if (i + 1 < nct) { *(LAS v4u*)(KBUF((i + 1) & 1) + koff) = kreg; *(LAS v4u*)(VBUF((i + 1) & 1) + voff) = vreg; }
        __syncthreads(); }
    { const float g0 = sigmoid_f(gp[0]);
#pragma unroll
      for (int rr = 0; rr < 16; ++rr) { osum[0][rr] = g0 * o[0][rr]; osum[1][rr] = g0 * o[1][rr]; } }
    { const int tkl = lane >> 3, part = lane & 7, tk = 8 * wave + tkl; unsigned key[8];
      { const f32x4 a0 = *(const LAS f32x4*)(impA + tk * 64 + part * 8), a1 = *(const LAS f32x4*)(impA + tk * 64 + part * 8 + 4), b0 = *(const LAS f32x4*)(impB + tk * 64 + part * 8), b1 = *(const LAS f32x4*)(impB + tk * 64 + part * 8 + 4);
        const float im[8] = {a0.x + b0.x, a0.y + b0.y, a0.z + b0.z, a0.w + b0.w, a1.x + b1.x, a1.y + b1.y, a1.z + b1.z, a1.w + b1.w};
#pragma unroll
        for (int e2 = 0; e2 < 8; ++e2) { const int n = part * 8 + e2; const bool forced = (n == 0) || (n == cur) || (n == cur - 1); key[e2] = n <= cur ? (forced ? 0x7F000000u : __float_as_uint(im[e2]) + 1u) : 0u; } }
      unsigned Tk = 0u;
#pragma unroll 1
      for (int bb = 30; bb >= 0; --bb) { const unsigned cand = Tk | (1u << bb); int c = 0;
#pragma unroll
          for (int e2 = 0; e2 < 8; ++e2) c += key[e2] >= cand ? 1 : 0;
          c += __builtin_amdgcn_update_dpp(0, c, 0xB1, 0xF, 0xF, true); c += __builtin_amdgcn_update_dpp(0, c, 0x4E, 0xF, 0xF, true); c += __builtin_amdgcn_update_dpp(0, c, 0x141, 0xF, 0xF, true);
          Tk = c >= 16 ? cand : Tk; }
      int cg = 0, le = 0;
#pragma unroll
      for (int e2 = 0; e2 < 8; ++e2) { cg += key[e2] > Tk ? 1 : 0; le += key[e2] == Tk ? 1 : 0; }
      cg += __builtin_amdgcn_update_dpp(0, cg, 0xB1, 0xF, 0xF, true); cg += __builtin_amdgcn_update_dpp(0, cg, 0x4E, 0xF, 0xF, true); cg += __builtin_amdgcn_update_dpp(0, cg, 0x141, 0xF, 0xF, true);
      int incl = le;
#pragma unroll
      for (int o2 = 1; o2 < 8; o2 <<= 1) { const int v = __shfl_up(incl, o2, 8); if (part >= o2) incl += v; }
      int before = incl - le; const int need = 16 - cg; unsigned byte = 0u;
#pragma unroll
      for (int e2 = 0; e2 < 8; ++e2) { const bool eq = key[e2] == Tk; const bool selb = (key[e2] > Tk || (eq && before < need)) && (part * 8 + e2 <= cur); before += eq ? 1 : 0; byte |= selb ? (1u << e2) : 0u; }
      ((LAS unsigned char*)masks)[tk * 8 + part] = (unsigned char)byte;
      __hip_atomic_fetch_or(uni, (unsigned long long)byte << (8 * part), __ATOMIC_RELAXED, __HIP_MEMORY_SCOPE_WORKGROUP); }
    __syncthreads();
    unsigned long long todo = uni[0]; const unsigned long long mymask = masks[tl];
#define NSA_LOAD(kp_, vp_, n_) { kreg = *(const v4u*)((kp_) + (size_t)(n_) * 4096 + goff); vreg = *(const v4u*)((vp_) + (size_t)(n_) * 4096 + goff); }
#define NSA_STORE(i_) { *(LAS v4u*)(KBUF((i_) & 1) + koff) = kreg; *(LAS v4u*)(VBUF((i_) & 1) + voff) = vreg; }
#define NSA_FAST(i_, t0v_) { nsa_qk(p0, p1, KBUF((i_) & 1), qf, q, h); nsa_fast(p0, p1, bo0, bo1, (t0v_), m, l, o); nsa_pv(o, p0, p1, VBUF((i_) & 1), lane, h); }
#define NSA_STEP(CHECK_, i_, basef_, cst_, klo_, khi_) { nsa_qk(p0, p1, KBUF((i_) & 1), qf, q, h); nsa_bias<CHECK_>(p0, p1, (basef_), slope2, (cst_), (klo_), (khi_), h); nsa_online(p0, p1, m, l, o); nsa_pv(o, p0, p1, VBUF((i_) & 1), lane, h); }
    {
        float m = -INFINITY, l = 0.f; const float cst = -slope2 * tf;
#pragma unroll
        for (int rr = 0; rr < 16; ++rr) { o[0][rr] = 0.f; o[1][rr] = 0.f; bo0[rr] = slope2 * (float)((rr & 3) + 8 * (rr >> 2)); bo1[rr] = slope2 * (float)((rr & 3) + 8 * (rr >> 2) + 32); }
        todo &= ~(1ull << cur);
        NSA_LOAD(ksp, vsp, cur) NSA_STORE(0) __syncthreads();
        int i = 0, nn = todo ? 63 - __clzll((long long)todo) : -1; if (nn >= 0) todo &= ~(1ull << nn);
        if (nn >= 0) NSA_LOAD(ksp, vsp, nn)
        NSA_STEP(true, 0, (float)(cur * 64), cst, 0.f, tf)
        if (nn >= 0) NSA_STORE(1)
        __syncthreads();
#pragma unroll 1
        while (nn >= 0) { const int n = nn; ++i; nn = todo ? 63 - __clzll((long long)todo) : -1; if (nn >= 0) todo &= ~(1ull << nn);
            if (nn >= 0) NSA_LOAD(ksp, vsp, nn)
            const bool sel = (mymask >> n) & 1ull;
            NSA_FAST(i, sel ? fmaf(slope2, (float)(n * 64 + 4 * h), cst) : -INFINITY)
            if (nn >= 0) NSA_STORE(i + 1)
            __syncthreads(); }
        l += __shfl_xor(l, 32); const float gs = sigmoid_f(gp[1]) / l;
#pragma unroll
        for (int rr = 0; rr < 16; ++rr) { osum[0][rr] += gs * o[0][rr]; osum[1][rr] += gs * o[1][rr]; }
    }
    {
        float m = -INFINITY, l = 0.f; const float cst = -slope2 * tf;
#pragma unroll
        for (int rr = 0; rr < 16; ++rr) { o[0][rr] = 0.f; o[1][rr] = 0.f; }
        const int nw = tile < 8 ? tile + 1 : 9, nmid = nw < 8 ? nw : 8;
        NSA_LOAD(kwp, vwp, tile) NSA_STORE(0) __syncthreads();
        if (nw > 1) NSA_LOAD(kwp, vwp, tile - 1)
        NSA_STEP(true, 0, (float)(tile * 64), cst, 0.f, tf)
        if (nw > 1) NSA_STORE(1)
        __syncthreads();
#pragma unroll 1
        for (int i = 1; i < nmid; ++i) { const int jt = tile - i;
            if (i + 1 < nw) NSA_LOAD(kwp, vwp, jt - 1)
            NSA_FAST(i, fmaf(slope2, (float)(jt * 64 + 4 * h), cst))
            if (i + 1 < nw) NSA_STORE(i + 1)
            __syncthreads(); }
        if (nw == 9) { NSA_STEP(true, 8, (float)((tile - 8) * 64), cst, tf - 511.f, 1e9f) __syncthreads(); }
        l += __shfl_xor(l, 32); const float gs = sigmoid_f(gp[2]) / l;
#pragma unroll
        for (int rr = 0; rr < 16; ++rr) { osum[0][rr] += gs * o[0][rr]; osum[1][rr] += gs * o[1][rr]; }
    }
#undef NSA_LOAD
#undef NSA_STORE
#undef NSA_STEP
#undef NSA_FAST
    { bf16* yp = (bf16*)(P.ws + WS_Y) + tg * DM + g * 256 + r * 64 + 4 * h;
#pragma unroll
      for (int dt = 0; dt < 2; ++dt)
#pragma unroll
          for (int a = 0; a < 4; ++a) { v2u w; w.x = cvtpk(osum[dt][4 * a], osum[dt][4 * a + 1]); w.y = cvtpk(osum[dt][4 * a + 2], osum[dt][4 * a + 3]); *(v2u*)(yp + dt * 32 + a * 8) = w; } }
#undef KBUF
#undef VBUF
}
__device__ __forceinline__ void phase_nsa(const Params& P, LAS unsigned char* lds) {
    for (int it = blockIdx.x; it < 2048; it += gridDim.x) { const int rnd = it / 256, c = it % 256; const int bg = c & 31, tile = 63 - 8 * rnd - (c >> 5); nsa_item(P, lds, bg, tile); }
}

__device__ __forceinline__ void xatt_item(const Params& P, LAS unsigned char* lds, int l, int bh, int blk) {
    int tid_l = threadIdx.x; asm volatile("" : "+v"(tid_l)); const int tid = tid_l, lane = tid & 63, wave = tid >> 6, q = lane & 31, h = lane >> 5;
    const int b = bh >> 2, hh = bh & 3; const size_t t = (size_t)b * SEQ + blk * 256 + wave * 32 + q;
    const bf16* kvp = (const bf16*)(P.ws + WS_MEMKV) + (size_t)(b * 256) * 4096 + l * 2048 + hh * 256;
    const bf16* qp = (const bf16*)(P.ws + WS_QXA) + t * DM + hh * 256 + 8 * h;
#pragma unroll
    for (int half = 0; half < 2; ++half) { v4u kr[8];
#pragma unroll
        for (int i = 0; i < 8; ++i) { const int p = tid + 512 * (half * 8 + i); kr[i] = *(const v4u*)(kvp + (size_t)(p >> 5) * 4096 + (p & 31) * 8); }
#pragma unroll
        for (int i = 0; i < 8; ++i) { const int p = tid + 512 * (half * 8 + i); *(LAS v4u*)(lds + (p >> 5) * 528 + (p & 31) * 16) = kr[i]; } }
    bf16x8 qf[16];
#pragma unroll
    for (int ks = 0; ks < 16; ++ks) qf[ks] = *(const bf16x8*)(qp + 16 * ks);
    __syncthreads();
    const float C = 0.0625f * LOG2E_F;
    v4u pk[16]; float m = 0.f, lsum = 0.f, f0 = 1.f;
#pragma unroll
    for (int half = 0; half < 2; ++half) {
        f32x16 s[4];
#pragma unroll
        for (int kt = 0; kt < 4; ++kt) {
#pragma unroll
            for (int r = 0; r < 16; ++r) s[kt][r] = 0.f;
            LAS const unsigned char* kb = lds + (half * 128 + kt * 32 + q) * 528 + h * 16;
#pragma unroll
            for (int ks = 0; ks < 16; ++ks) s[kt] = __builtin_amdgcn_mfma_f32_32x32x16_bf16(*(const LAS bf16x8*)(kb + ks * 32), qf[ks], s[kt], 0, 0, 0); }
        float mx = s[0][0];
#pragma unroll
        for (int kt = 0; kt < 4; ++kt)
#pragma unroll
            for (int r = 0; r < 16; ++r) mx = fmaxf(mx, s[kt][r]);
        mx = fmaxf(mx, __shfl_xor(mx, 32)) * C;
        const float mn = half == 0 ? mx : fmaxf(m, mx);
        if (half == 1) { f0 = __builtin_amdgcn_exp2f(m - mn); lsum *= f0; }
        m = mn;
        float sum = 0.f;
#pragma unroll
        for (int kt = 0; kt < 4; ++kt) {
#pragma unroll
            for (int r = 0; r < 16; ++r) { s[kt][r] = __builtin_amdgcn_exp2f(fmaf(s[kt][r], C, -mn)); sum += s[kt][r]; }
#pragma unroll
            for (int e = 0; e < 2; ++e) { v4u w; w.x = cvtpk(s[kt][8 * e + 0], s[kt][8 * e + 1]); w.y = cvtpk(s[kt][8 * e + 2], s[kt][8 * e + 3]); w.z = cvtpk(s[kt][8 * e + 4], s[kt][8 * e + 5]); w.w = cvtpk(s[kt][8 * e + 6], s[kt][8 * e + 7]); pk[half * 8 + kt * 2 + e] = w; } }
        lsum += sum;
    }
    lsum += __shfl_xor(lsum, 32); const float invl = 1.f / lsum;
    __syncthreads();
#pragma unroll
    for (int c = 0; c < 2; ++c) { v4u vr[8];
#pragma unroll
        for (int i = 0; i < 8; ++i) { const int p = tid + 512 * i; vr[i] = *(const v4u*)(kvp + 1024 + (size_t)(p >> 4) * 4096 + c * 128 + (p & 15) * 8); }
#pragma unroll
        for (int i = 0; i < 8; ++i) { const int p = tid + 512 * i; *(LAS v4u*)(lds + c * 65536 + ((p & 15) >> 2) * 16384 + (p >> 4) * 64 + (p & 3) * 16) = vr[i]; } }
    __syncthreads();
    bf16* yp = (bf16*)(P.ws + WS_Y) + t * DM + hh * 256 + 4 * h;
    LAS const unsigned char* vp = lds + (4 * h + ((lane & 15) >> 2)) * 64 + ((lane >> 4) & 1) * 32 + (lane & 3) * 8;
#pragma unroll 1
    for (int dt = 0; dt < 8; ++dt) { f32x16 o;
#pragma unroll
        for (int r = 0; r < 16; ++r) o[r] = 0.f;
        LAS const unsigned char* vd = vp + dt * 16384;
#pragma unroll
        for (int s = 0; s < 8; ++s) { const v4i16 lo = __builtin_amdgcn_ds_read_tr16_b64_v4i16((LAS v4i16*)(vd + s * 1024)), hi = __builtin_amdgcn_ds_read_tr16_b64_v4i16((LAS v4i16*)(vd + s * 1024 + 512));
            o = __builtin_amdgcn_mfma_f32_32x32x16_bf16((bf16x8){lo[0], lo[1], lo[2], lo[3], hi[0], hi[1], hi[2], hi[3]}, __builtin_bit_cast(bf16x8, pk[s]), o, 0, 0, 0); }
#pragma unroll
        for (int r = 0; r < 16; ++r) o[r] *= f0;
#pragma unroll
        for (int s = 8; s < 16; ++s) { const v4i16 lo = __builtin_amdgcn_ds_read_tr16_b64_v4i16((LAS v4i16*)(vd + s * 1024)), hi = __builtin_amdgcn_ds_read_tr16_b64_v4i16((LAS v4i16*)(vd + s * 1024 + 512));
            o = __builtin_amdgcn_mfma_f32_32x32x16_bf16((bf16x8){lo[0], lo[1], lo[2], lo[3], hi[0], hi[1], hi[2], hi[3]}, __builtin_bit_cast(bf16x8, pk[s]), o, 0, 0, 0); }
#pragma unroll
        for (int a = 0; a < 4; ++a) { v2u w; w.x = cvtpk(o[4 * a] * invl, o[4 * a + 1] * invl); w.y = cvtpk(o[4 * a + 2] * invl, o[4 * a + 3] * invl); *(v2u*)(yp + dt * 32 + a * 8) = w; } }
    __syncthreads();
}
__device__ __forceinline__ void phase_xatt(const Params& P, LAS unsigned char* lds, int l) {
    for (int it = blockIdx.x; it < 512; it += gridDim.x) { const int c = it % 256, k = it / 256; xatt_item(P, lds, l, c & 31, (c >> 5) + 8 * k); }
}

constexpr size_t WS_DN = 344 * MiB, DN_CHUNK_BYTES = 73728, WS_EGL = 488 * MiB;
constexpr int DNA_RHS = 0, DNA_QB = 65536, DNA_KB = 82944, DNA_AM = 100352, DNA_SSQ = 118784, DNA_GC = 126976;
__device__ __forceinline__ void dna_item(const Params& P, LAS unsigned char* lds, int item) {
    int tid_l = threadIdx.x; asm volatile("" : "+v"(tid_l)); const int tid = tid_l, lane = tid & 63, wave = tid >> 6;
    const int bh = item >> 6, n = item & 63, b = bh >> 2, h = bh & 3, sb = n * 64; const size_t rb = (size_t)b * SEQ;
    const bf16* z = (const bf16*)(P.ws + WS_Z); const float* ba = (const float*)(P.ws + WS_BA); const float* cw = P.in[I_A_CONV];
    unsigned char* ob = P.ws + WS_DN + (size_t)item * DN_CHUNK_BYTES;
    LAS float* rhs = (LAS float*)(lds + DNA_RHS); LAS float* Am = (LAS float*)(lds + DNA_AM); LAS float* ssq = (LAS float*)(lds + DNA_SSQ);
    LAS float* gcs = (LAS float*)(lds + DNA_GC); LAS float* bet = gcs + 64; LAS float* egc = gcs + 128; LAS float* ekd = gcs + 192;
    const float SC = 0.08838834764831845f;
    if (wave == 0) { const size_t t = rb + sb + lane; const float bl = ba[t * 8 + h], al = ba[t * 8 + 4 + h] + P.in[I_A_DTB][h]; const float sp = al > 20.f ? al : log1pf(__expf(al));
        float g = -__expf(P.in[I_A_ALOG][h]) * sp;
#pragma unroll
        for (int o = 1; o < 64; o <<= 1) { const float v = __shfl_up(g, o); if (lane >= o) g += v; }
        const float gl = __shfl(g, 63);
        gcs[lane] = g; bet[lane] = sigmoid_f(bl); egc[lane] = __expf(g); ekd[lane] = __expf(gl - g);
        if (lane == 63) ((float*)(P.ws + WS_EGL))[item] = __expf(g); }
    { const int gd = tid & 15, tq = tid >> 4, d0 = gd * 8;
      f32x4 wa[3][4][2]; v4u za[3][2][4];
#pragma unroll
      for (int part = 0; part < 3; ++part) { const int ch0 = part * 512 + h * 128 + d0;
#pragma unroll
          for (int kk = 0; kk < 4; ++kk) { wa[part][kk][0] = *(const f32x4*)(cw + kk * 1536 + ch0); wa[part][kk][1] = *(const f32x4*)(cw + kk * 1536 + ch0 + 4); }
#pragma unroll
          for (int tt = 0; tt < 2; ++tt)
#pragma unroll
              for (int kk = 0; kk < 4; ++kk) { const int sp = sb + tq + 32 * tt - 3 + kk; za[part][tt][kk] = (v4u){0u, 0u, 0u, 0u}; if (sp >= 0) za[part][tt][kk] = *(const v4u*)(z + (rb + sp) * 2560 + 512 + ch0); } }
      __builtin_amdgcn_sched_barrier(0);
      __syncthreads();
#pragma unroll
      for (int part = 0; part < 3; ++part) {
#pragma unroll
          for (int tt = 0; tt < 2; ++tt) { const int tl = tq + 32 * tt;
              float a[8];
#pragma unroll
              for (int e2 = 0; e2 < 8; ++e2) a[e2] = 0.f;
#pragma unroll
              for (int kk = 0; kk < 4; ++kk) { const v4u zv = za[part][tt][kk]; const f32x4 w0 = wa[part][kk][0], w1 = wa[part][kk][1];
                  a[0] += w0.x * bf2f(zv.x & 0xffff); a[1] += w0.y * bf2f(zv.x >> 16); a[2] += w0.z * bf2f(zv.y & 0xffff); a[3] += w0.w * bf2f(zv.y >> 16);
                  a[4] += w1.x * bf2f(zv.z & 0xffff); a[5] += w1.y * bf2f(zv.z >> 16); a[6] += w1.z * bf2f(zv.w & 0xffff); a[7] += w1.w * bf2f(zv.w >> 16); }
              float q2 = 0.f;
#pragma unroll
              for (int e2 = 0; e2 < 8; ++e2) { a[e2] = a[e2] * __builtin_amdgcn_rcpf(1.f + __builtin_amdgcn_exp2f(-LOG2E_F * a[e2])); q2 += a[e2] * a[e2]; }
              if (part < 2) {
                  q2 += __shfl_xor(q2, 1); q2 += __shfl_xor(q2, 2); q2 += __shfl_xor(q2, 4); q2 += __shfl_xor(q2, 8);
                  const float rs = rsqrtf(q2 + EPS);
#pragma unroll
                  for (int e2 = 0; e2 < 8; ++e2) a[e2] *= rs;
                  v4u wv; wv.x = cvtpk(a[0], a[1]); wv.y = cvtpk(a[2], a[3]); wv.z = cvtpk(a[4], a[5]); wv.w = cvtpk(a[6], a[7]);
                  *(LAS v4u*)(lds + (part == 0 ? DNA_QB : DNA_KB) + tl * 272 + d0 * 2) = wv;
                  if (part == 0) { const float f = SC * egc[tl]; v4u g4; g4.x = cvtpk(a[0] * f, a[1] * f); g4.y = cvtpk(a[2] * f, a[3] * f); g4.z = cvtpk(a[4] * f, a[5] * f); g4.w = cvtpk(a[6] * f, a[7] * f);
                      *(v4u*)(ob + 16384 + (((tl >> 4) * 4 + (d0 >> 5)) * 64 + (tl & 15) + 16 * ((d0 >> 3) & 3)) * 16) = g4; }
                  else { const float f = ekd[tl], fb = bet[tl] * egc[tl];
                      *(LAS f32x4*)(rhs + tl * 256 + d0) = (f32x4){a[0] * fb, a[1] * fb, a[2] * fb, a[3] * fb}; *(LAS f32x4*)(rhs + tl * 256 + d0 + 4) = (f32x4){a[4] * fb, a[5] * fb, a[6] * fb, a[7] * fb};
                      bf16* kd = (bf16*)(ob + 32768) + ((((d0 >> 4) * 2 + (tl >> 5)) * 64 + 16 * ((tl >> 3) & 3)) * 8) + (tl & 7);
#pragma unroll
                      for (int e2 = 0; e2 < 8; ++e2) kd[(((d0 & 15) + e2) * 8)] = (bf16)f2bf(a[e2] * f); } }
              else { const float fb = bet[tl];
                  *(LAS f32x4*)(rhs + tl * 256 + 128 + d0) = (f32x4){a[0] * fb, a[1] * fb, a[2] * fb, a[3] * fb}; *(LAS f32x4*)(rhs + tl * 256 + 128 + d0 + 4) = (f32x4){a[4] * fb, a[5] * fb, a[6] * fb, a[7] * fb}; } } } }
    __syncthreads();
    if (wave < 6) { const int isq = wave >= 3, jb = wave - 3 * isq, it = jb >= 1, jt = jb == 2; const int q = lane & 31, hh = lane >> 5;
        f32x16 d;
#pragma unroll
        for (int r = 0; r < 16; ++r) d[r] = 0.f;
        LAS const unsigned char* ap = lds + (isq ? DNA_QB : DNA_KB) + (it * 32 + q) * 272 + hh * 16; LAS const unsigned char* bp = lds + DNA_KB + (jt * 32 + q) * 272 + hh * 16;
#pragma unroll
        for (int ks = 0; ks < 8; ++ks) d = __builtin_amdgcn_mfma_f32_32x32x16_bf16(*(const LAS bf16x8*)(ap + ks * 32), *(const LAS bf16x8*)(bp + ks * 32), d, 0, 0, 0);
        const int j = jt * 32 + q; const float gj = gcs[j];
#pragma unroll
        for (int r = 0; r < 16; ++r) { const int i = it * 32 + (r & 3) + 8 * (r >> 2) + 4 * hh; const float dec = __expf(fminf(gcs[i] - gj, 0.f));
            if (!isq) Am[(j & 1) * 2304 + i * 36 + (j >> 1)] = i > j ? d[r] * bet[i] * dec : 0.f;
            else ((bf16*)(ob + 65536))[((((i >> 4) * 2 + (j >> 5)) * 64 + (i & 15) + 16 * ((j >> 3) & 3)) * 8) + (j & 7)] = (bf16)f2bf(i >= j ? d[r] * SC * dec : 0.f); } }
    else if (wave == 6) { const v4u z4 = {0u, 0u, 0u, 0u}; *(v4u*)(ob + 65536 + ((0 * 2 + 1) * 64 + lane) * 16) = z4; *(v4u*)(ob + 65536 + ((1 * 2 + 1) * 64 + lane) * 16) = z4; }
    __syncthreads();
    if (tid < 256) { const int cp = tid >> 1, par = tid & 1, c = 2 * cp; LAS const float* Ap = Am + par * 2304; f2v x[32];
#pragma unroll
      for (int jj = 0; jj < 32; ++jj) x[jj] = (f2v){0.f, 0.f};
      f32x4 ab[2][8]; f2v rb[2]; f2v xl[4] = {{0.f, 0.f}, {0.f, 0.f}, {0.f, 0.f}, {0.f, 0.f}};
      rb[0] = *(const LAS f2v*)(rhs + c);
      unsigned* wp = (unsigned*)((bf16*)ob + (((c >> 5) * 64 + 16 * ((c >> 3) & 3)) * 8) + (c & 7));
      const int dv = c - 128; unsigned char* up = ob + 49152 + (((dv >> 4) * 4) * 64 + (dv & 15)) * 8;
#pragma unroll
      for (int i = 0; i < 64; ++i) {
          if (i + 1 < 64) {
#pragma unroll
              for (int j4 = 0; j4 < ((i + 2) / 2 + 3) / 4; ++j4) ab[(i + 1) & 1][j4] = *(const LAS f32x4*)(Ap + (i + 1) * 36 + 4 * j4);
              rb[(i + 1) & 1] = *(const LAS f2v*)(rhs + (i + 1) * 256 + c); }
          __builtin_amdgcn_sched_barrier(0);
          f2v acc = {0.f, 0.f};
#pragma unroll
          for (int jj = 0; jj < (i + 1) / 2; ++jj) { const float a = ab[i & 1][jj >> 2][jj & 3]; acc = acc + (f2v){a, a} * x[jj]; }
          acc.x += __int_as_float(__builtin_amdgcn_update_dpp(0, __float_as_int(acc.x), 0xB1, 0xF, 0xF, true)); acc.y += __int_as_float(__builtin_amdgcn_update_dpp(0, __float_as_int(acc.y), 0xB1, 0xF, 0xF, true));
          const f2v xi = rb[i & 1] - acc;
          x[i >> 1] = ((i & 1) == par) ? xi : x[i >> 1];
          xl[i & 3] = xi;
          if (tid < 128) { if ((i & 1) == par) wp[(((i >> 4) * 4) * 64 + (i & 15)) * 4] = cvtpk(xi.x, xi.y); }
          else if ((i & 3) == 3 && ((i >> 2) & 1) == par) { v2u w0, w1; w0.x = cvtpk(xl[0].x, xl[1].x); w0.y = cvtpk(xl[2].x, xl[3].x); w1.x = cvtpk(xl[0].y, xl[1].y); w1.y = cvtpk(xl[2].y, xl[3].y);
              unsigned char* u0 = up + (((i >> 2) >> 2) * 64 + 16 * ((i >> 2) & 3)) * 8; *(v2u*)u0 = w0; *(v2u*)(u0 + 8) = w1; }
          __builtin_amdgcn_sched_barrier(0);
      } }
    __syncthreads();
}
__device__ __forceinline__ void phase_dna(const Params& P, LAS unsigned char* lds) { for (int it = blockIdx.x; it < 2048; it += gridDim.x) dna_item(P, lds, it); }

typedef float f32x4v __attribute__((ext_vector_type(4)));
struct DnFrag { bf16x8 m1[4]; bf16x8 at[2]; bf16x8 kd[2]; v2u u; float eg; };
__device__ __forceinline__ void dnb_load(DnFrag& f, const unsigned char* base, const float* egl, int n, int wave, int lane, int sl) {
    const unsigned char* cb = base + (size_t)n * DN_CHUNK_BYTES; const int ct = wave & 3;
    const unsigned char* m1 = cb + (wave < 4 ? 0 : 16384) + ((ct * 4) * 64 + lane) * 16;
#pragma unroll
    for (int ks = 0; ks < 4; ++ks) f.m1[ks] = *(const bf16x8*)(m1 + ks * 1024);
#pragma unroll
    for (int ks = 0; ks < 2; ++ks) f.kd[ks] = *(const bf16x8*)(cb + 32768 + ((wave * 2 + ks) * 64 + lane) * 16);
    if (wave < 4) f.u = *(const v2u*)(cb + 49152 + ((sl * 4 + ct) * 64 + lane) * 8);
    else {
#pragma unroll
        for (int ks = 0; ks < 2; ++ks) f.at[ks] = *(const bf16x8*)(cb + 65536 + ((ct * 2 + ks) * 64 + lane) * 16); }
    f.eg = egl[n];
}
__device__ __forceinline__ void phase_dnb(const Params& P, LAS unsigned char* lds) {
    int tid_l = threadIdx.x; asm volatile("" : "+v"(tid_l)); const int tid = tid_l, lane = tid & 63, wave = __builtin_amdgcn_readfirstlane(tid >> 6);
    const int x = blockIdx.x; if (x >= 256) return;
    const int xcd = x & 7, idx = x >> 3, bh = xcd * 4 + (idx >> 3), sl = idx & 7, b = bh >> 2, h = bh & 3, ct = wave & 3;
    const unsigned char* base = P.ws + WS_DN + (size_t)bh * 64 * DN_CHUNK_BYTES; const float* egl = (const float*)(P.ws + WS_EGL) + bh * 64;
    bf16* yo = (bf16*)(P.ws + WS_Y) + ((size_t)b * SEQ + 16 * ct + 4 * (lane >> 4)) * DM + 512 + h * 128 + sl * 16 + (lane & 15);
    LAS unsigned char* St = lds; LAS unsigned char* vnT = lds + 4352;
    LAS const unsigned char* stb = St + (lane & 15) * 272 + (lane >> 4) * 16; LAS const unsigned char* vnb = vnT + (lane & 15) * 144 + (lane >> 4) * 16;
    if (tid < 272) *(LAS v4u*)(St + tid * 16) = (v4u){0u, 0u, 0u, 0u};
    f32x4v Sacc = {0.f, 0.f, 0.f, 0.f};
    DnFrag fr[4];
#pragma unroll
    for (int u = 0; u < 4; ++u) dnb_load(fr[u], base, egl, u, wave, lane, sl);
    __syncthreads();
#pragma unroll 1
    for (int n0 = 0; n0 < 64; n0 += 4) {
#pragma unroll
        for (int u = 0; u < 4; ++u) { const int n = n0 + u;
            f32x4v acc = {0.f, 0.f, 0.f, 0.f};
#pragma unroll
            for (int ks = 0; ks < 4; ++ks) acc = __builtin_amdgcn_mfma_f32_16x16x32_bf16(fr[u].m1[ks], *(const LAS bf16x8*)(stb + ks * 64), acc, 0, 0, 0);
            if (wave < 4) { const float u0 = bf2f(fr[u].u.x & 0xffff), u1 = bf2f(fr[u].u.x >> 16), u2 = bf2f(fr[u].u.y & 0xffff), u3 = bf2f(fr[u].u.y >> 16);
                v2u w; w.x = cvtpk(u0 - acc[0], u1 - acc[1]); w.y = cvtpk(u2 - acc[2], u3 - acc[3]); *(LAS v2u*)(vnT + (lane & 15) * 144 + (16 * ct + 4 * (lane >> 4)) * 2) = w; }
            __syncthreads();
            const bf16x8 v0 = *(const LAS bf16x8*)(vnb), v1 = *(const LAS bf16x8*)(vnb + 64);
            if (wave >= 4) { acc = __builtin_amdgcn_mfma_f32_16x16x32_bf16(fr[u].at[0], v0, acc, 0, 0, 0); acc = __builtin_amdgcn_mfma_f32_16x16x32_bf16(fr[u].at[1], v1, acc, 0, 0, 0);
                bf16* yp = yo + (size_t)n * 64 * DM;
#pragma unroll
                for (int r = 0; r < 4; ++r) yp[(size_t)r * DM] = (bf16)f2bf(acc[r]); }
            Sacc = Sacc * fr[u].eg;
            Sacc = __builtin_amdgcn_mfma_f32_16x16x32_bf16(fr[u].kd[0], v0, Sacc, 0, 0, 0); Sacc = __builtin_amdgcn_mfma_f32_16x16x32_bf16(fr[u].kd[1], v1, Sacc, 0, 0, 0);
            { v2u w; w.x = cvtpk(Sacc[0], Sacc[1]); w.y = cvtpk(Sacc[2], Sacc[3]); *(LAS v2u*)(St + (lane & 15) * 272 + (16 * wave + 4 * (lane >> 4)) * 2) = w; }
            dnb_load(fr[u], base, egl, n + 4 < 64 ? n + 4 : 63, wave, lane, sl);
            __syncthreads();
        }
    }
}
__device__ __forceinline__ void phase_dnc(const Params& P, LAS unsigned char* lds) {
    int tid_l = threadIdx.x; asm volatile("" : "+v"(tid_l)); const int tid = tid_l, lane = tid & 63, wave = tid >> 6;
    const int gw = blockIdx.x * NWAVES + wave, NGW = gridDim.x * NWAVES;
    const bf16* z = (const bf16*)(P.ws + WS_Z); bf16* y = (bf16*)(P.ws + WS_Y);
    float on[8];
#pragma unroll
    for (int e = 0; e < 8; ++e) on[e] = P.in[I_A_ONORM][(lane & 15) * 8 + e];
    for (int it0 = gw; it0 < T; it0 += 4 * NGW) {
        const int hh = lane >> 4, d0 = (lane & 15) * 8; v4u ov[4], gv[4];
#pragma unroll
        for (int u = 0; u < 4; ++u) { const int it = it0 + u * NGW; if (it < T) { ov[u] = *(const v4u*)(y + (size_t)it * DM + 512 + hh * 128 + d0); gv[u] = *(const v4u*)(z + (size_t)it * 2560 + 2048 + hh * 128 + d0); } }
#pragma unroll
        for (int u = 0; u < 4; ++u) { const int it = it0 + u * NGW; if (it >= T) break;
            float o[8] = {bf2f(ov[u].x & 0xffff), bf2f(ov[u].x >> 16), bf2f(ov[u].y & 0xffff), bf2f(ov[u].y >> 16), bf2f(ov[u].z & 0xffff), bf2f(ov[u].z >> 16), bf2f(ov[u].w & 0xffff), bf2f(ov[u].w >> 16)};
            const float g[8] = {bf2f(gv[u].x & 0xffff), bf2f(gv[u].x >> 16), bf2f(gv[u].y & 0xffff), bf2f(gv[u].y >> 16), bf2f(gv[u].z & 0xffff), bf2f(gv[u].z >> 16), bf2f(gv[u].w & 0xffff), bf2f(gv[u].w >> 16)};
            float s = 0.f;
#pragma unroll
            for (int e = 0; e < 8; ++e) s += o[e] * o[e];
            s += __shfl_xor(s, 1); s += __shfl_xor(s, 2); s += __shfl_xor(s, 4); s += __shfl_xor(s, 8);
            const float rs = rsqrtf(s * (1.f / 128.f) + EPS);
#pragma unroll
            for (int e = 0; e < 8; ++e) o[e] = o[e] * rs * on[e] * (g[e] * __builtin_amdgcn_rcpf(1.f + __builtin_amdgcn_exp2f(-LOG2E_F * g[e])));
            v4u w; w.x = cvtpk(o[0], o[1]); w.y = cvtpk(o[2], o[3]); w.z = cvtpk(o[4], o[5]); w.w = cvtpk(o[6], o[7]);
            *(v4u*)(y + (size_t)it * DM + 512 + hh * 128 + d0) = w; } }
    phase_pool(P, lds);
}

constexpr size_t WS_CTL = 118 * MiB; constexpr int CTL_BYTES = 16384, LDS_CTL_OFF = 147392;
#define XB_TMO      128
#define XB_XCNT(j)  (256  + 64 * (j))
#define XB_XSUB(j)  (1280 + 64 * (j))
#define XB_XGEN(j)  (2304 + 64 * (j))
#define XB_TOP      3328
#define XB_TOPGEN   3392
#define XCD_BAR_WORDS 3456
#define XB_SPIN_CAP (1u << 18)

__device__ __forceinline__ unsigned xb_ld(unsigned* p)              { return __hip_atomic_load(p, __ATOMIC_RELAXED, __HIP_MEMORY_SCOPE_AGENT); }
__device__ __forceinline__ unsigned xb_add(unsigned* p, unsigned v) { return __hip_atomic_fetch_add(p, v, __ATOMIC_RELAXED, __HIP_MEMORY_SCOPE_AGENT); }
__device__ __forceinline__ unsigned xb_xcc_id() { return (unsigned)__builtin_amdgcn_s_getreg((3 << 11) | 20) & 0xFu; }
#define XB_SPIN(cond, bar) do { unsigned _sp = 0; while (cond) { __builtin_amdgcn_s_sleep(1); \
    if ((++_sp & 255u) == 0u) { if (xb_ld(&(bar)[XB_TMO])) break; if (_sp > XB_SPIN_CAP) { atomicAdd(&(bar)[XB_TMO], 1u); break; } } } } while (0)

struct XcdBarrier {
    unsigned* bar; unsigned x;
    volatile LAS unsigned* st;
};

__device__ __forceinline__ XcdBarrier xcd_barrier_post(unsigned* bar, volatile LAS unsigned* st) {
    XcdBarrier b; b.bar = bar; b.x = xb_xcc_id(); b.st = st;
    if (threadIdx.x == 0) (void)xb_add(&bar[XB_XCNT(b.x)], 1u);
    return b;
}
__device__ __forceinline__ void xcd_barrier_complete(unsigned* bar, unsigned x, unsigned& nloc, unsigned& nx) {
    const unsigned G = gridDim.x * gridDim.y * gridDim.z;
    unsigned sum, cnt, mine, sp = 0u;
    for (;;) {
        sum = 0u; cnt = 0u; mine = 0u;
#pragma unroll
        for (unsigned j = 0; j < 16; ++j) { const unsigned c = xb_ld(&bar[XB_XCNT(j)]); sum += c; cnt += (c > 0u) ? 1u : 0u; mine = (j == x) ? c : mine; }
        if (sum == G) break;
        __builtin_amdgcn_s_sleep(1);
        if ((++sp & 255u) == 0u) { if (xb_ld(&bar[XB_TMO])) break; if (sp > XB_SPIN_CAP) { atomicAdd(&bar[XB_TMO], 1u); break; } }
    }
    nloc = mine > 0u ? mine : 1u; nx = cnt > 0u ? cnt : 1u;
}

__device__ __forceinline__ void xcd_barrier(const XcdBarrier& b) {
    asm volatile("s_waitcnt vmcnt(0)" ::: "memory");
    __syncthreads();
    if (threadIdx.x == 0) {
        unsigned* bar = b.bar;
        __builtin_amdgcn_s_waitcnt(0);
        unsigned nloc = b.st[0], nx = b.st[1];
        if (nloc == 0u) { xcd_barrier_complete(bar, b.x, nloc, nx); b.st[0] = nloc; b.st[1] = nx; }
        const unsigned old = xb_add(&bar[XB_XSUB(b.x)], 1u);
        const unsigned gen = old / nloc;
        if (old + 1u == (gen + 1u) * nloc) {
            __builtin_amdgcn_fence(__ATOMIC_RELEASE, "agent");
            asm volatile("s_waitcnt vmcnt(0)" ::: "memory");
            const unsigned og = xb_add(&bar[XB_TOP], 1u);
            const unsigned tg = og / nx;
            if (og + 1u == (tg + 1u) * nx) xb_add(&bar[XB_TOPGEN], 1u);
            else XB_SPIN(xb_ld(&bar[XB_TOPGEN]) == tg, bar);
            __builtin_amdgcn_fence(__ATOMIC_ACQUIRE, "agent");
            xb_add(&bar[XB_XGEN(b.x)], 1u);
            asm volatile("s_waitcnt vmcnt(0)" ::: "memory");
        } else {
            XB_SPIN(xb_ld(&bar[XB_XGEN(b.x)]) == gen, bar);
            __builtin_amdgcn_fence(__ATOMIC_ACQUIRE, "agent");
            asm volatile("s_waitcnt vmcnt(0)" ::: "memory");
        }
    }
    __syncthreads();
}

constexpr int LDS_RS_OFF = 131072;
template <class E> __device__ __forceinline__ void run_gemm(LAS unsigned char* lds, const bf16* A, const bf16* Bt, int M, int N, int K, const E& e, const float* ss = nullptr) {
    pg8::Gemm g{A, Bt, M, N, K}; pg8::StaticOrder So; So.init(M, N, (int)gridDim.x, (int)blockIdx.x);
    if (ss) { pg8::Unit u; LAS float* rs = (LAS float*)(lds + LDS_RS_OFF);
        for (int i = 0; So.next(i, u); ++i) { const int r = threadIdx.x; if (r < 256) rs[256 * i + r] = pg8::row_rstd(ss, u.pm * 256 + r); }
        __syncthreads(); }
    pg8::gemm_phase<E, pg8::StaticOrder, true, true>(lds, g, So, e);
}
constexpr int N_PHASES = 22;
#ifndef MK_PER_PHASE
#define MK_PER_PHASE 0
#endif

template <int ph> __device__ __forceinline__ void do_phase(const Params& P, LAS unsigned char* lds) {
    unsigned char* ws = P.ws;
    bf16* xh = (bf16*)(ws + WS_XH); float* ss = (float*)(ws + WS_SS); bf16* yb = (bf16*)(ws + WS_Y); bf16* zb = (bf16*)(ws + WS_Z);
    if constexpr (ph == 0) phase_prologue(P, lds);
    else if constexpr (ph == 1) {
        pg8::Gemm g{xh, (const bf16*)(ws + WS_AIN), T, 2816, 1024, (const bf16*)(ws + WS_MEMH), (const bf16*)(ws + WS_XKV)};
        pg8::DualOrder So; So.init(T, 2816, 2048, 4096, (int)gridDim.x, (int)blockIdx.x);
        { pg8::Unit u; LAS float* rs = (LAS float*)(lds + LDS_RS_OFF);
          for (int i = 0; So.next(i, u); ++i) { const int r = threadIdx.x; if (r < 256 && u.kind == 0) rs[256 * i + r] = pg8::row_rstd(ss, u.pm * 256 + r); }
          __syncthreads(); }
        pg8::EpiDual<pg8::EpiInA, pg8::EpiBf<0>> e{{zb, (float*)(ws + WS_BA), (LAS float*)(lds + LDS_RS_OFF)}, {(bf16*)(ws + WS_MEMKV), 4096, nullptr, 1.f}};
        pg8::gemm_phase<pg8::EpiDual<pg8::EpiInA, pg8::EpiBf<0>>, pg8::DualOrder, true, true>(lds, g, So, e); }
    else if constexpr (ph == 2) phase_dna(P, lds);
    else if constexpr (ph == 3) phase_dnb(P, lds);
    else if constexpr (ph == 4) phase_dnc(P, lds);
    else if constexpr (ph == 11) { pg8::EpiInC e{zb, zb + (size_t)T * 1024, (float*)(ws + WS_GATES), (LAS float*)(lds + LDS_RS_OFF)}; run_gemm(lds, xh, (const bf16*)(ws + WS_CIN), T, 2816, 1024, e, ss); }
    else if constexpr (ph == 12) { const int kvs = (int)blockIdx.x >> 5;
        if (kvs < 2) { pg8::EpiF32 e{(float*)(ws + (kvs ? WS_P01V : WS_P01K)), 256};
            pg8::Gemm g{zb + (size_t)T * 1024 + (size_t)kvs * KV_KIND, (const bf16*)(ws + (kvs ? WS_CMPV : WS_CMPK)), 8192, 256, 1024}; pg8::StaticOrder So; So.init(8192, 256, (int)gridDim.x, (int)blockIdx.x & 31);
            pg8::gemm_phase<pg8::EpiF32, pg8::StaticOrder, true, true>(lds, g, So, e);
            pg8::Unit u; So.next(0, u);
            __builtin_amdgcn_fence(__ATOMIC_RELEASE, "agent"); asm volatile("s_waitcnt vmcnt(0)" ::: "memory"); __syncthreads(); __builtin_amdgcn_fence(__ATOMIC_ACQUIRE, "agent"); asm volatile("s_waitcnt vmcnt(0)" ::: "memory");
            cmpfin_bg(P, lds, kvs, u.pm); }
        else phase_conv_late(P, lds, ((int)blockIdx.x - 64) * NWAVES + (int)(threadIdx.x >> 6), ((int)gridDim.x - 64) * NWAVES); }
    else if constexpr (ph == 13) { }
    else if constexpr (ph == 14) phase_nsa(P, lds);
    else if constexpr (ph == 21) phase_final(P);
    else { constexpr int l = ph >= 15 ? 1 : 0, k = ph - (l ? 15 : 5);
        if constexpr (k == 1) {
            { pg8::EpiBf<0> e{(bf16*)(ws + WS_QXA), 1024, (LAS float*)(lds + LDS_RS_OFF), 1.f}; run_gemm(lds, xh, (const bf16*)(ws + WS_XQ) + (size_t)l * 1048576, T, 1024, 1024, e, ss); } }
        else if constexpr (k == 2) phase_xatt(P, lds, l);
        else if constexpr (k == 4) { pg8::EpiBf<1> e{(bf16*)(ws + WS_HMID), 4096, (LAS float*)(lds + LDS_RS_OFF), 1.f}; run_gemm(lds, xh, (const bf16*)(ws + WS_F1) + (size_t)l * 4194304, T, 4096, 1024, e, ss); }
        else { const bf16* A = k == 5 ? (const bf16*)(ws + WS_HMID) : yb; constexpr int K = k == 5 ? 4096 : 1024;
            const bf16* Bt = k == 0 ? (const bf16*)(ws + (l ? WS_COUT : WS_AOUT)) : k == 3 ? (const bf16*)(ws + WS_XO) + (size_t)l * 1048576 : (const bf16*)(ws + WS_F2) + (size_t)l * 4194304;
            if constexpr (ph == 5) { pg8::EpiRes<true> e{xh, ss, P.in[I_X]}; run_gemm(lds, A, Bt, T, 1024, K, e); }
            else { pg8::EpiRes<false> e{xh, ss, nullptr}; run_gemm(lds, A, Bt, T, 1024, K, e); } } }
}
__global__ void __launch_bounds__(NTHR, 2) trunk_fwd(Params P) {
    extern __shared__ __attribute__((aligned(16))) unsigned char lds_raw[];
    LAS unsigned char* lds = (LAS unsigned char*)lds_raw;
    cg::grid_group grid = cg::this_grid();
    const int lo = P.ph_lo, hi = P.ph_hi;
#ifndef PROBE_PH
#define PROBE_PH -1
#endif
    if (threadIdx.x < 2) ((LAS unsigned*)(lds + LDS_CTL_OFF))[threadIdx.x] = 0u;
    __syncthreads();
    const XcdBarrier bar = xcd_barrier_post((unsigned*)(P.ws + WS_CTL), (volatile LAS unsigned*)(lds + LDS_CTL_OFF));
    if (P.ph_lo < 0) grid.sync();
#define SEAM(k) { xcd_barrier(bar); }
#define RUN(k) if (lo <= (k) && (k) < hi) { if ((k) == PROBE_PH) { do_phase<(k)>(P, lds); SEAM(k) } do_phase<(k)>(P, lds); if ((k) + 1 < hi) SEAM(k) }
    RUN(0) RUN(1) RUN(2) RUN(3) RUN(4) RUN(5) RUN(6) RUN(7) RUN(8) RUN(9) RUN(10) RUN(11) RUN(12) RUN(14) RUN(15) RUN(16) RUN(17) RUN(18) RUN(19) RUN(20) RUN(21)
#undef RUN
}

extern "C" void kernel_launch(void* const* d_in, const int* in_sizes, int n_in, void* d_out, int out_size, void* d_ws, size_t ws_size, hipStream_t stream) {
    static int grid = 0;
    if (grid == 0) {
        if (n_in != N_IN || in_sizes[0] != T * DM || out_size != T * DM || ws_size < WS_END) { fprintf(stderr, "kernel_launch: unexpected shapes (n_in %d, in0 %d, out %d, ws %zu)\n", n_in, n_in > 0 ? in_sizes[0] : -1, out_size, ws_size); grid = -1; return; }
        int dev = 0, cus = 0, per_cu = 0;
        if (hipGetDevice(&dev) != hipSuccess || hipDeviceGetAttribute(&cus, hipDeviceAttributeMultiprocessorCount, dev) != hipSuccess) { grid = -1; return; }
        if (hipFuncSetAttribute((const void*)trunk_fwd, hipFuncAttributeMaxDynamicSharedMemorySize, LDS_BYTES) != hipSuccess) { fprintf(stderr, "kernel_launch: hipFuncSetAttribute failed\n"); grid = -1; return; }
        if (hipOccupancyMaxActiveBlocksPerMultiprocessor(&per_cu, (const void*)trunk_fwd, NTHR, LDS_BYTES) != hipSuccess || per_cu < 1) { fprintf(stderr, "kernel_launch: occupancy query says %d blocks/CU\n", per_cu); (void)hipGetLastError(); grid = -1; return; }
        grid = cus;
        fprintf(stderr, "kernel_launch: %d CUs, %d blocks/CU by the occupancy query, grid %d\n", cus, per_cu, grid);
    }
    if (grid < 0) return;
    Params p{};
    for (int i = 0; i < N_IN; ++i) p.in[i] = (const float*)d_in[i];
    p.out = (float*)d_out; p.ws = (unsigned char*)d_ws;
#if MK_PER_PHASE
    for (int ph = 0; ph < N_PHASES; ++ph) { p.ph_lo = ph; p.ph_hi = ph + 1; hipLaunchKernelGGL(trunk_fwd, dim3(grid), dim3(NTHR), LDS_BYTES, stream, p); }
#else
    p.ph_lo = 0; p.ph_hi = N_PHASES;
    if (hipMemsetAsync((char*)d_ws + WS_CTL, 0, CTL_BYTES, stream) != hipSuccess) { fprintf(stderr, "kernel_launch: memset of the barrier words failed\n"); return; }
    void* args[] = {&p};
    hipError_t e = hipLaunchCooperativeKernel((const void*)trunk_fwd, dim3(grid), dim3(NTHR), args, LDS_BYTES, stream);
    if (e != hipSuccess) fprintf(stderr, "kernel_launch: cooperative launch failed: %s (grid %d)\n", hipGetErrorString(e), grid);
#endif
}
```

Measured before the change: 2.919 ms.

## Fold softmax scale into Q, pre-seed ALiBi bias, and overlap several loads

Several unrelated micro-optimizations land together. The softmax scale and log2e are folded into Q in the input-projection epilogue, and the ALiBi offsets are passed as the MFMA accumulator init, which removes per-score multiply-adds in NSA. Next-tile K/V loads are issued earlier across branch boundaries, and the DeltaNet conv loads are hoisted ahead of the gate computation. The padded weight-row prep is reorganised, the x RMS prep is unrolled four rows at a time, and the triangular solve uses four partial accumulators to shorten its dependency chain. Together these touch precision of Q (scaled before bf16 rounding) and register pressure.

```diff
diff --git a/kernel.hip b/kernel.hip
--- a/kernel.hip
+++ b/kernel.hip
@@ -257,9 +257,9 @@
         for (int ai = 0; ai < 2; ++ai)
 #pragma unroll
             for (int m = 0; m < 4; ++m) { const int row = row0 + ai * HALF + m * 16; const float sc = rs[256 * u.ui + ai * HALF + wr * 64 + m * 16 + fr];
-                if (u.pn < 4) { bf16_t* rowp = q + (size_t)row * 1024 + col0;
-#pragma unroll
-                    for (int bj = 0; bj < 2; ++bj) *(u32x4*)(rowp + bj * HALF) = pack8(acc[ai][bj][m][0] * sc, acc[ai][bj][m][1] * sc);
+                if (u.pn < 4) { bf16_t* rowp = q + (size_t)row * 1024 + col0; const float sq = sc * 0.18033688011112042f;
+#pragma unroll
+                    for (int bj = 0; bj < 2; ++bj) *(u32x4*)(rowp + bj * HALF) = pack8(acc[ai][bj][m][0] * sq, acc[ai][bj][m][1] * sq);
                 } else if (u.pn < 10) { const int b = row >> 12, s = row & 4095;
 #pragma unroll
                     for (int bj = 0; bj < 2; ++bj) { const int cp = col0 + bj * HALF - 1024, kind = cp >> 8, g = (cp >> 6) & 3, d = cp & 63;
@@ -360,9 +360,11 @@
         TJOB(P.in[I_C_W1V] + 131072, 1024, 128, 128, nullptr, (bf16*)(ws + WS_CMPV), 128)
     }
     const int gt = blockIdx.x * NTHR + tid, NGT = gridDim.x * NTHR;
-    for (int i = gt; i < 256 * 1024; i += NGT) { const int k = i >> 8, j = i & 255;
-        { float v = 0.f; if (j < 8) v = P.in[I_A_LN][k] * P.in[I_A_WIN][(size_t)k * 2568 + 2560 + j]; ((bf16*)(ws + WS_AIN))[(size_t)(2560 + j) * 1024 + k] = (bf16)f2bf(v); }
-        { float v = 0.f; if (j < 48) v = P.in[I_C_LN][k] * P.in[I_C_WIN][(size_t)k * 2608 + 2560 + j]; ((bf16*)(ws + WS_CIN))[(size_t)(2560 + j) * 1024 + k] = (bf16)f2bf(v); } }
+    for (int i = gt; i < 56 * 1024; i += NGT) { const int j = i >> 10, kk = i & 1023;
+        if (j < 8) ((bf16*)(ws + WS_AIN))[(size_t)(2560 + j) * 1024 + kk] = (bf16)f2bf(P.in[I_A_LN][kk] * P.in[I_A_WIN][(size_t)kk * 2568 + 2560 + j]);
+        else ((bf16*)(ws + WS_CIN))[(size_t)(2560 + j - 8) * 1024 + kk] = (bf16)f2bf(P.in[I_C_LN][kk] * P.in[I_C_WIN][(size_t)kk * 2608 + 2560 + j - 8]); }
+    for (int i = gt; i < (248 + 208) * 128; i += NGT) { const int row = i >> 7, pc = i & 127; const v4u z4 = {0u, 0u, 0u, 0u};
+        if (row < 248) *(v4u*)((bf16*)(ws + WS_AIN) + (size_t)(2568 + row) * 1024 + pc * 8) = z4; else *(v4u*)((bf16*)(ws + WS_CIN) + (size_t)(2608 + row - 248) * 1024 + pc * 8) = z4; }
     for (int i = gt; i < 4 * 128 * 128; i += NGT) { const int g = i >> 14, d = (i >> 7) & 127, c = i & 127; ((bf16*)(ws + WS_POOLW))[i] = (bf16)f2bf(P.in[I_A_POOLW][(size_t)g * 16384 + c * 128 + d] * P.in[I_A_POOLS][g * 128 + d]); }
     if (gw < 256) { const int n = gw & 127; const float* pe = gw < 128 ? P.in[I_C_PEK] : P.in[I_C_PEV]; const float* w1 = gw < 128 ? P.in[I_C_W1K] : P.in[I_C_W1V];
         float s = 0.f;
@@ -370,14 +372,20 @@
         for (int j = 0; j < 32; ++j) { const int i = lane + 64 * j; s += pe[i] * w1[(size_t)i * 128 + n]; }
         s = wave_sum(s); if (lane == 0) ((float*)(ws + WS_CBIAS))[gw] = s; }
     { bf16* xh = (bf16*)(ws + WS_XH); float* ss = (float*)(ws + WS_SS);
-      for (int m = gw; m < T; m += NGW) { const f32x4* xr = (const f32x4*)(P.in[I_X] + (size_t)m * DM) + lane; f32x4 v[4]; float s = 0.f;
-#pragma unroll
-          for (int j = 0; j < 4; ++j) { v[j] = xr[64 * j]; s += (v[j].x * v[j].x + v[j].y * v[j].y) + (v[j].z * v[j].z + v[j].w * v[j].w); }
-          s = wave_sum(s);
-          v2u* o8 = (v2u*)(xh + (size_t)m * DM) + lane;
-#pragma unroll
-          for (int j = 0; j < 4; ++j) { v2u w; w.x = pk2(v[j].x, v[j].y); w.y = pk2(v[j].z, v[j].w); o8[64 * j] = w; }
-          if (lane < 16) ss[(size_t)m * 16 + lane] = lane == 0 ? s : 0.f; } }
+      for (int m0 = gw; m0 < T; m0 += 4 * NGW) { f32x4 v[4][4];
+#pragma unroll
+          for (int u = 0; u < 4; ++u) { const int m = m0 + u * NGW; if (m < T) { const f32x4* xr = (const f32x4*)(P.in[I_X] + (size_t)m * DM) + lane;
+#pragma unroll
+                  for (int j = 0; j < 4; ++j) v[u][j] = xr[64 * j]; } }
+#pragma unroll
+          for (int u = 0; u < 4; ++u) { const int m = m0 + u * NGW; if (m >= T) break; float s = 0.f;
+#pragma unroll
+              for (int j = 0; j < 4; ++j) s += (v[u][j].x * v[u][j].x + v[u][j].y * v[u][j].y) + (v[u][j].z * v[u][j].z + v[u][j].w * v[u][j].w);
+              s = wave_sum(s);
+              v2u* o8 = (v2u*)(xh + (size_t)m * DM) + lane;
+#pragma unroll
+              for (int j = 0; j < 4; ++j) { v2u w; w.x = pk2(v[u][j].x, v[u][j].y); w.y = pk2(v[u][j].z, v[u][j].w); o8[64 * j] = w; }
+              if (lane < 16) ss[(size_t)m * 16 + lane] = lane == 0 ? s : 0.f; } } }
     { bf16* mh = (bf16*)(ws + WS_MEMH);
       for (int m = gw; m < 2048; m += NGW) { const f32x4* xr = (const f32x4*)(P.in[I_MEM] + (size_t)m * DM) + lane; f32x4 v[4]; float s = 0.f;
 #pragma unroll
@@ -648,15 +656,14 @@
     x += __int_as_float(__builtin_amdgcn_update_dpp(0, __float_as_int(x), 0x4E, 0xF, 0xF, true));
     return x;
 }
-__device__ __forceinline__ void nsa_qk(f32x16& p0, f32x16& p1, LAS const unsigned char* kb, const bf16x8 (&qf)[4], int q, int h) {
-#pragma unroll
-    for (int r = 0; r < 16; ++r) { p0[r] = 0.f; p1[r] = 0.f; }
+__device__ __forceinline__ void nsa_qk(f32x16& p0, f32x16& p1, LAS const unsigned char* kb, const bf16x8 (&qf)[4], int q, int h, const f32x16& init) {
+    p0 = init; p1 = init;
 #pragma unroll
     for (int ks = 0; ks < 4; ++ks) { const bf16x8 a0 = *(const LAS bf16x8*)(kb + q * 144 + ks * 32 + h * 16), a1 = *(const LAS bf16x8*)(kb + (q + 32) * 144 + ks * 32 + h * 16);
         p0 = __builtin_amdgcn_mfma_f32_32x32x16_bf16(a0, qf[ks], p0, 0, 0, 0); p1 = __builtin_amdgcn_mfma_f32_32x32x16_bf16(a1, qf[ks], p1, 0, 0, 0); }
 }
 template <bool CHECK> __device__ __forceinline__ void nsa_bias(f32x16& p0, f32x16& p1, float basef, float slopeK, float cst, float klo, float khi, int h) {
-    const float C = 0.125f * LOG2E_F; const float i0 = basef + 4.f * (float)h; const float t0v = fmaf(slopeK, i0, cst);
+    const float C = 1.f; const float i0 = basef + 4.f * (float)h; const float t0v = fmaf(slopeK, i0, cst);
 #pragma unroll
     for (int r = 0; r < 16; ++r) { const float off = (float)((r & 3) + 8 * (r >> 2));
         float v0 = fmaf(p0[r], C, fmaf(slopeK, off, t0v)), v1 = fmaf(p1[r], C, fmaf(slopeK, off + 32.f, t0v));
@@ -696,19 +703,15 @@
 }
 
 typedef float f2v __attribute__((ext_vector_type(2)));
-__device__ __forceinline__ void nsa_fast(f32x16& p0, f32x16& p1, const f32x16& bo0, const f32x16& bo1, float t0v, float& m, float& l, f32x16 (&o)[2]) {
-    const float C = 0.125f * LOG2E_F; const f2v C2 = {C, C};
-#pragma unroll
-    for (int k = 0; k < 8; ++k) { f2v a = {p0[2 * k], p0[2 * k + 1]}, b = {p1[2 * k], p1[2 * k + 1]}; const f2v ba = {bo0[2 * k], bo0[2 * k + 1]}, bb = {bo1[2 * k], bo1[2 * k + 1]};
-        a = a * C2 + ba; b = b * C2 + bb; p0[2 * k] = a.x; p0[2 * k + 1] = a.y; p1[2 * k] = b.x; p1[2 * k + 1] = b.y; }
-    float mx = __builtin_fmaxf(p0[0], p1[0]);
-#pragma unroll
-    for (int r = 1; r < 16; ++r) mx = __builtin_fmaxf(__builtin_fmaxf(mx, p0[r]), p1[r]);
-    mx += t0v; mx = __builtin_fmaxf(mx, __shfl_xor(mx, 32));
-    const float mn = __builtin_fmaxf(m, mx), mu = (mn == -INFINITY) ? 0.f : mn; const float f = __builtin_amdgcn_exp2f(m - mu), d = mu - t0v; const f2v d2 = {d, d};
+__device__ __forceinline__ void nsa_fast(f32x16& p0, f32x16& p1, float c32, float t0v, float& m, float& l, f32x16 (&o)[2]) {
+    float mx0 = p0[0], mx1 = p1[0];
+#pragma unroll
+    for (int r = 1; r < 16; r += 2) { mx0 = __builtin_fmaxf(__builtin_fmaxf(mx0, p0[r]), p0[r < 15 ? r + 1 : r]); mx1 = __builtin_fmaxf(__builtin_fmaxf(mx1, p1[r]), p1[r < 15 ? r + 1 : r]); }
+    float mx = __builtin_fmaxf(mx0, mx1 + c32) + t0v; mx = __builtin_fmaxf(mx, __shfl_xor(mx, 32));
+    const float mn = __builtin_fmaxf(m, mx), mu = (mn == -INFINITY) ? 0.f : mn; const float f = __builtin_amdgcn_exp2f(m - mu), d = mu - t0v, d1 = d - c32; const f2v d2 = {d, d}, d12 = {d1, d1};
     f2v s2 = {0.f, 0.f};
 #pragma unroll
-    for (int k = 0; k < 8; ++k) { f2v a = {p0[2 * k], p0[2 * k + 1]}, b = {p1[2 * k], p1[2 * k + 1]}; a = a - d2; b = b - d2;
+    for (int k = 0; k < 8; ++k) { f2v a = {p0[2 * k], p0[2 * k + 1]}, b = {p1[2 * k], p1[2 * k + 1]}; a = a - d2; b = b - d12;
         a.x = __builtin_amdgcn_exp2f(a.x); a.y = __builtin_amdgcn_exp2f(a.y); b.x = __builtin_amdgcn_exp2f(b.x); b.y = __builtin_amdgcn_exp2f(b.y);
         s2 = s2 + a; s2 = s2 + b; p0[2 * k] = a.x; p0[2 * k + 1] = a.y; p1[2 * k] = b.x; p1[2 * k + 1] = b.y; }
     l = l * f + (s2.x + s2.y); m = mn;
@@ -739,7 +742,9 @@
     v4u kreg, vreg;
 #define KBUF(i) (lds + NSA_KB + (i) * 9216)
 #define VBUF(i) (lds + NSA_VB + (i) * 8192)
-    f32x16 osum[2], o[2], p0, p1, bo0, bo1;
+    f32x16 osum[2], o[2], p0, p1, bo0, zero16;
+#pragma unroll
+    for (int rr = 0; rr < 16; ++rr) zero16[rr] = 0.f;
     const int nct = (((t0 + 32) >> 4) >> 6) + 1;
     const float cmaxf = t >= 31 ? (float)((t - 31) >> 4) : -1.f; const float cstc = slope2 * (31.f - tf), slopec = 16.f * slope2;
     float m1 = -INFINITY, l1 = 0.f;
@@ -747,7 +752,8 @@
 #pragma unroll 1
     for (int i = 0; i < nct; ++i) { const int ct = nct - 1 - i;
         if (i + 1 < nct) kreg = *(const v4u*)(ckp + (size_t)(ct - 1) * 4096 + goff);
-        nsa_qk(p0, p1, KBUF(i & 1), qf, q, h); nsa_bias<true>(p0, p1, (float)(ct * 64), slopec, cstc, 0.f, cmaxf, h);
+        else { kreg = *(const v4u*)(ckp + (size_t)(nct - 1) * 4096 + goff); vreg = *(const v4u*)(cvp + (size_t)(nct - 1) * 4096 + goff); }
+        nsa_qk(p0, p1, KBUF(i & 1), qf, q, h, zero16); nsa_bias<true>(p0, p1, (float)(ct * 64), slopec, cstc, 0.f, cmaxf, h);
         { const float mx = nsa_rowmax(p0, p1), mn = fmaxf(m1, mx), mu = (mn == -INFINITY) ? 0.f : mn; float sum = 0.f;
 #pragma unroll
           for (int rr = 0; rr < 16; ++rr) sum += __builtin_amdgcn_exp2f(p0[rr] - mu) + __builtin_amdgcn_exp2f(p1[rr] - mu);
@@ -758,12 +764,12 @@
     const float inv1 = l1 > 0.f ? 1.f / l1 : 0.f, mu1 = (m1 == -INFINITY) ? 0.f : m1;
 #pragma unroll
     for (int rr = 0; rr < 16; ++rr) { o[0][rr] = 0.f; o[1][rr] = 0.f; }
-    kreg = *(const v4u*)(ckp + (size_t)(nct - 1) * 4096 + goff); vreg = *(const v4u*)(cvp + (size_t)(nct - 1) * 4096 + goff);
     *(LAS v4u*)(KBUF(0) + koff) = kreg; *(LAS v4u*)(VBUF(0) + voff) = vreg; __syncthreads();
 #pragma unroll 1
     for (int i = 0; i < nct; ++i) { const int ct = nct - 1 - i;
         if (i + 1 < nct) { kreg = *(const v4u*)(ckp + (size_t)(ct - 1) * 4096 + goff); vreg = *(const v4u*)(cvp + (size_t)(ct - 1) * 4096 + goff); }
-        nsa_qk(p0, p1, KBUF(i & 1), qf, q, h); nsa_bias<true>(p0, p1, (float)(ct * 64), slopec, cstc, 0.f, cmaxf, h);
+        else { kreg = *(const v4u*)(ksp + (size_t)cur * 4096 + goff); vreg = *(const v4u*)(vsp + (size_t)cur * 4096 + goff); }
+        nsa_qk(p0, p1, KBUF(i & 1), qf, q, h, zero16); nsa_bias<true>(p0, p1, (float)(ct * 64), slopec, cstc, 0.f, cmaxf, h);
 #pragma unroll
         for (int rr = 0; rr < 16; ++rr) { p0[rr] = __builtin_amdgcn_exp2f(p0[rr] - mu1) * inv1; p1[rr] = __builtin_amdgcn_exp2f(p1[rr] - mu1) * inv1; }
 #pragma unroll
@@ -805,22 +811,22 @@
     unsigned long long todo = uni[0]; const unsigned long long mymask = masks[tl];
 #define NSA_LOAD(kp_, vp_, n_) { kreg = *(const v4u*)((kp_) + (size_t)(n_) * 4096 + goff); vreg = *(const v4u*)((vp_) + (size_t)(n_) * 4096 + goff); }
 #define NSA_STORE(i_) { *(LAS v4u*)(KBUF((i_) & 1) + koff) = kreg; *(LAS v4u*)(VBUF((i_) & 1) + voff) = vreg; }
-#define NSA_FAST(i_, t0v_) { nsa_qk(p0, p1, KBUF((i_) & 1), qf, q, h); nsa_fast(p0, p1, bo0, bo1, (t0v_), m, l, o); nsa_pv(o, p0, p1, VBUF((i_) & 1), lane, h); }
-#define NSA_STEP(CHECK_, i_, basef_, cst_, klo_, khi_) { nsa_qk(p0, p1, KBUF((i_) & 1), qf, q, h); nsa_bias<CHECK_>(p0, p1, (basef_), slope2, (cst_), (klo_), (khi_), h); nsa_online(p0, p1, m, l, o); nsa_pv(o, p0, p1, VBUF((i_) & 1), lane, h); }
+#define NSA_FAST(i_, t0v_) { nsa_qk(p0, p1, KBUF((i_) & 1), qf, q, h, bo0); nsa_fast(p0, p1, 32.f * slope2, (t0v_), m, l, o); nsa_pv(o, p0, p1, VBUF((i_) & 1), lane, h); }
+#define NSA_STEP(CHECK_, i_, basef_, cst_, klo_, khi_) { nsa_qk(p0, p1, KBUF((i_) & 1), qf, q, h, zero16); nsa_bias<CHECK_>(p0, p1, (basef_), slope2, (cst_), (klo_), (khi_), h); nsa_online(p0, p1, m, l, o); nsa_pv(o, p0, p1, VBUF((i_) & 1), lane, h); }
     {
         float m = -INFINITY, l = 0.f; const float cst = -slope2 * tf;
 #pragma unroll
-        for (int rr = 0; rr < 16; ++rr) { o[0][rr] = 0.f; o[1][rr] = 0.f; bo0[rr] = slope2 * (float)((rr & 3) + 8 * (rr >> 2)); bo1[rr] = slope2 * (float)((rr & 3) + 8 * (rr >> 2) + 32); }
+        for (int rr = 0; rr < 16; ++rr) { o[0][rr] = 0.f; o[1][rr] = 0.f; bo0[rr] = slope2 * (float)((rr & 3) + 8 * (rr >> 2)); }
         todo &= ~(1ull << cur);
-        NSA_LOAD(ksp, vsp, cur) NSA_STORE(0) __syncthreads();
+        NSA_STORE(0) __syncthreads();
         int i = 0, nn = todo ? 63 - __clzll((long long)todo) : -1; if (nn >= 0) todo &= ~(1ull << nn);
-        if (nn >= 0) NSA_LOAD(ksp, vsp, nn)
+        if (nn >= 0) NSA_LOAD(ksp, vsp, nn) else NSA_LOAD(kwp, vwp, tile)
         NSA_STEP(true, 0, (float)(cur * 64), cst, 0.f, tf)
         if (nn >= 0) NSA_STORE(1)
         __syncthreads();
 #pragma unroll 1
         while (nn >= 0) { const int n = nn; ++i; nn = todo ? 63 - __clzll((long long)todo) : -1; if (nn >= 0) todo &= ~(1ull << nn);
-            if (nn >= 0) NSA_LOAD(ksp, vsp, nn)
+            if (nn >= 0) NSA_LOAD(ksp, vsp, nn) else NSA_LOAD(kwp, vwp, tile)
             const bool sel = (mymask >> n) & 1ull;
             NSA_FAST(i, sel ? fmaf(slope2, (float)(n * 64 + 4 * h), cst) : -INFINITY)
             if (nn >= 0) NSA_STORE(i + 1)
@@ -834,7 +840,7 @@
 #pragma unroll
         for (int rr = 0; rr < 16; ++rr) { o[0][rr] = 0.f; o[1][rr] = 0.f; }
         const int nw = tile < 8 ? tile + 1 : 9, nmid = nw < 8 ? nw : 8;
-        NSA_LOAD(kwp, vwp, tile) NSA_STORE(0) __syncthreads();
+        NSA_STORE(0) __syncthreads();
         if (nw > 1) NSA_LOAD(kwp, vwp, tile - 1)
         NSA_STEP(true, 0, (float)(tile * 64), cst, 0.f, tf)
         if (nw > 1) NSA_STORE(1)
@@ -953,6 +959,17 @@
     LAS float* rhs = (LAS float*)(lds + DNA_RHS); LAS float* Am = (LAS float*)(lds + DNA_AM); LAS float* ssq = (LAS float*)(lds + DNA_SSQ);
     LAS float* gcs = (LAS float*)(lds + DNA_GC); LAS float* bet = gcs + 64; LAS float* egc = gcs + 128; LAS float* ekd = gcs + 192;
     const float SC = 0.08838834764831845f;
+    { const int gd = tid & 15, tq = tid >> 4, d0 = gd * 8;
+      f32x4 wa[3][4][2]; v4u za[3][2][4];
+#pragma unroll
+      for (int part = 0; part < 3; ++part) { const int ch0 = part * 512 + h * 128 + d0;
+#pragma unroll
+          for (int kk = 0; kk < 4; ++kk) { wa[part][kk][0] = *(const f32x4*)(cw + kk * 1536 + ch0); wa[part][kk][1] = *(const f32x4*)(cw + kk * 1536 + ch0 + 4); }
+#pragma unroll
+          for (int tt = 0; tt < 2; ++tt)
+#pragma unroll
+              for (int kk = 0; kk < 4; ++kk) { const int sp = sb + tq + 32 * tt - 3 + kk; za[part][tt][kk] = (v4u){0u, 0u, 0u, 0u}; if (sp >= 0) za[part][tt][kk] = *(const v4u*)(z + (rb + sp) * 2560 + 512 + ch0); } }
+      __builtin_amdgcn_sched_barrier(0);
     if (wave == 0) { const size_t t = rb + sb + lane; const float bl = ba[t * 8 + h], al = ba[t * 8 + 4 + h] + P.in[I_A_DTB][h]; const float sp = al > 20.f ? al : log1pf(__expf(al));
         float g = -__expf(P.in[I_A_ALOG][h]) * sp;
 #pragma unroll
@@ -960,17 +977,6 @@
         const float gl = __shfl(g, 63);
         gcs[lane] = g; bet[lane] = sigmoid_f(bl); egc[lane] = __expf(g); ekd[lane] = __expf(gl - g);
         if (lane == 63) ((float*)(P.ws + WS_EGL))[item] = __expf(g); }
-    { const int gd = tid & 15, tq = tid >> 4, d0 = gd * 8;
-      f32x4 wa[3][4][2]; v4u za[3][2][4];
-#pragma unroll
-      for (int part = 0; part < 3; ++part) { const int ch0 = part * 512 + h * 128 + d0;
-#pragma unroll
-          for (int kk = 0; kk < 4; ++kk) { wa[part][kk][0] = *(const f32x4*)(cw + kk * 1536 + ch0); wa[part][kk][1] = *(const f32x4*)(cw + kk * 1536 + ch0 + 4); }
-#pragma unroll
-          for (int tt = 0; tt < 2; ++tt)
-#pragma unroll
-              for (int kk = 0; kk < 4; ++kk) { const int sp = sb + tq + 32 * tt - 3 + kk; za[part][tt][kk] = (v4u){0u, 0u, 0u, 0u}; if (sp >= 0) za[part][tt][kk] = *(const v4u*)(z + (rb + sp) * 2560 + 512 + ch0); } }
-      __builtin_amdgcn_sched_barrier(0);
       __syncthreads();
 #pragma unroll
       for (int part = 0; part < 3; ++part) {
@@ -1031,9 +1037,10 @@
               for (int j4 = 0; j4 < ((i + 2) / 2 + 3) / 4; ++j4) ab[(i + 1) & 1][j4] = *(const LAS f32x4*)(Ap + (i + 1) * 36 + 4 * j4);
               rb[(i + 1) & 1] = *(const LAS f2v*)(rhs + (i + 1) * 256 + c); }
           __builtin_amdgcn_sched_barrier(0);
-          f2v acc = {0.f, 0.f};
-#pragma unroll
-          for (int jj = 0; jj < (i + 1) / 2; ++jj) { const float a = ab[i & 1][jj >> 2][jj & 3]; acc = acc + (f2v){a, a} * x[jj]; }
+          f2v ac4[4] = {{0.f, 0.f}, {0.f, 0.f}, {0.f, 0.f}, {0.f, 0.f}};
+#pragma unroll
+          for (int jj = 0; jj < (i + 1) / 2; ++jj) { const float a = ab[i & 1][jj >> 2][jj & 3]; ac4[jj & 3] = ac4[jj & 3] + (f2v){a, a} * x[jj]; }
+          f2v acc = (ac4[0] + ac4[1]) + (ac4[2] + ac4[3]);
           acc.x += __int_as_float(__builtin_amdgcn_update_dpp(0, __float_as_int(acc.x), 0xB1, 0xF, 0xF, true)); acc.y += __int_as_float(__builtin_amdgcn_update_dpp(0, __float_as_int(acc.y), 0xB1, 0xF, 0xF, true));
           const f2v xi = rb[i & 1] - acc;
           x[i >> 1] = ((i & 1) == par) ? xi : x[i >> 1];
```

Measured after the change: 2.888 ms. About the same (-1.1%).
